# Performance work log

Measured on AMD Instinct MI355X. Metric: run time of the kernel, lower is better.

Reference implementation:

```python
"""One inference step of a conditioned hybrid decoder trunk (retention + GLA parallel head groups, SwiGLU FFN).

Each layer:
  mod = silu(c) @ w_ada + b_ada -> (shift1, scale1, gate1, shift2, scale2, gate2), one set per sequence
  h   = RMSNorm(x) * (1 + scale1) + shift1
  one combined input projection h @ w_in, columns split into
      retention group: q, k (4 heads x 128), v, output gate (4 heads x 128)
      GLA group      : q, k (4 heads x 64),  v, output gate (4 heads x 128), low-rank gate input (16)
  retention: rotary on q/k, fixed per-head decay gamma_h = 1 - 2^(-5-h), chunkwise-recurrent form
  GLA: per-token per-channel decay alpha_t = exp(logsigmoid(W2 W1 h + b) / 16), chunked form
  per-head RMSNorm, swish output gate, concat of both groups, one output projection
  x = x + gate1 * mix;  x = x + gate2 * SwiGLU(RMSNorm(x) * (1 + scale2) + shift2)
final RMSNorm.

Inputs:
  x_prompt  (BATCH, SEQ, D_MODEL), positions 0..SEQ-1, starting from zero state
  x_sample  (DEC_BATCH, DEC_SEQ, D_MODEL), positions PAST_LEN..PAST_LEN+DEC_SEQ-1
  state_ret (DEPTH, DEC_BATCH, RET_HEADS, RET_QK_DIM, RET_V_DIM)  retention state after PAST_LEN tokens
  state_gla (DEPTH, DEC_BATCH, GLA_HEADS, GLA_QK_DIM, GLA_V_DIM)  GLA state after PAST_LEN tokens
  c_prompt (BATCH, D_MODEL), c_sample (DEC_BATCH, D_MODEL)
  weights stacked with a leading DEPTH axis.
Returns the tuple:
  (y_prompt          (BATCH, SEQ, D_MODEL),
   y_sample          (DEC_BATCH, DEC_SEQ, D_MODEL),
   state_ret_prompt  (DEPTH, BATCH, RET_HEADS, RET_QK_DIM, RET_V_DIM),
   state_gla_prompt  (DEPTH, BATCH, GLA_HEADS, GLA_QK_DIM, GLA_V_DIM),
   state_ret_sample  (DEPTH, DEC_BATCH, RET_HEADS, RET_QK_DIM, RET_V_DIM),
   state_gla_sample  (DEPTH, DEC_BATCH, GLA_HEADS, GLA_QK_DIM, GLA_V_DIM))
"""
import jax, jax.numpy as jnp
from jax import lax
import numpy as np

D_MODEL = 1024
BATCH = 8
SEQ = 2048
DEPTH = 1
DEC_BATCH = 128
DEC_SEQ = 8
PAST_LEN = 16384

RET_HEADS = 4
RET_QK_DIM = 128
RET_V_DIM = D_MODEL // 2 // RET_HEADS
RET_WIDTH = RET_HEADS * RET_V_DIM
GLA_HEADS = 4
GLA_V_DIM = D_MODEL // 2 // GLA_HEADS
GLA_QK_DIM = GLA_V_DIM // 2
GLA_WIDTH = GLA_HEADS * GLA_V_DIM
GLA_GATE_RANK = 16
GLA_GATE_NORMALIZER = 16.0
MIX_WIDTH = RET_WIDTH + GLA_WIDTH
D_FF = -(-8 * D_MODEL // (3 * 256)) * 256
IN_SPLITS = (RET_HEADS * RET_QK_DIM, RET_HEADS * RET_QK_DIM, RET_WIDTH, RET_WIDTH,
             GLA_HEADS * GLA_QK_DIM, GLA_HEADS * GLA_QK_DIM, GLA_WIDTH, GLA_WIDTH, GLA_GATE_RANK)
IN_DIM = sum(IN_SPLITS)
RET_CHUNK = 128
GLA_CHUNK = 64
ROPE_BASE = 10000.0
EPS = 1e-6


def rmsnorm(x, gain):
    xf = x.astype(jnp.float32)
    y = xf * lax.rsqrt(jnp.mean(xf * xf, axis=-1, keepdims=True) + EPS)
    return (y * gain.astype(jnp.float32)).astype(x.dtype)


def rotary(x, pos):
    half = x.shape[-1] // 2
    inv = ROPE_BASE ** (-jnp.arange(half, dtype=jnp.float32) / half)
    ang = pos.astype(jnp.float32)[:, None] * inv[None, :]
    cos, sin = jnp.cos(ang), jnp.sin(ang)
    x1, x2 = x[..., :half], x[..., half:]
    return jnp.concatenate([x1 * cos - x2 * sin, x1 * sin + x2 * cos], axis=-1)


def to_chunks(a, chunk):
    B, H, L, d = a.shape
    return a.reshape(B, H, L // chunk, chunk, d).transpose(2, 0, 1, 3, 4)


def from_chunks(a):
    N, B, H, C, d = a.shape
    return a.transpose(1, 2, 0, 3, 4).reshape(B, H, N * C, d)


def retention_chunked(q, k, v, s0, log_gamma, chunk):
    """S_t = gamma S_{t-1} + k_t^T v_t, o_t = q_t S_t (exact chunkwise form).
    q,k: (B,H,L,dk) v: (B,H,L,dv) s0: (B,H,dk,dv) log_gamma: (H,)"""
    idx = jnp.arange(chunk, dtype=jnp.float32)
    lg = log_gamma[:, None]
    diff = idx[:, None] - idx[None, :]
    causal = diff >= 0
    decay_mat = jnp.where(causal[None], jnp.exp(lg[:, :, None] * jnp.where(causal, diff, 0.0)[None]), 0.0)
    q_dec = jnp.exp(lg * (idx + 1.0))[None, :, :, None]
    k_dec = jnp.exp(lg * (chunk - 1.0 - idx))[None, :, :, None]
    g_chunk = jnp.exp(log_gamma * chunk)[None, :, None, None]

    def step(s, inp):
        qi, ki, vi = inp
        att = jnp.einsum('bhid,bhjd->bhij', qi, ki) * decay_mat[None]
        o = jnp.einsum('bhij,bhjv->bhiv', att, vi) + jnp.einsum('bhid,bhdv->bhiv', qi * q_dec, s)
        s = s * g_chunk + jnp.einsum('bhjd,bhjv->bhdv', ki * k_dec, vi)
        return s, o

    s, o = lax.scan(step, s0, (to_chunks(q, chunk), to_chunks(k, chunk), to_chunks(v, chunk)))
    return from_chunks(o), s


def gla_chunked(q, k, v, g, s0, chunk):
    """S_t = diag(exp(g_t)) S_{t-1} + k_t^T v_t, o_t = q_t S_t (exact chunked form).
    q,k,g: (B,H,L,dk) with g <= 0, v: (B,H,L,dv), s0: (B,H,dk,dv)"""
    causal = jnp.tril(jnp.ones((chunk, chunk), dtype=bool))[None, None, :, :, None]

    def step(s, inp):
        qi, ki, vi, gi = inp
        b = jnp.cumsum(gi, axis=2)
        rel = jnp.where(causal, b[:, :, :, None, :] - b[:, :, None, :, :], -jnp.inf)
        att = jnp.einsum('bhid,bhjd,bhijd->bhij', qi, ki, jnp.exp(rel))
        o = jnp.einsum('bhij,bhjv->bhiv', att, vi) + jnp.einsum('bhid,bhdv->bhiv', qi * jnp.exp(b), s)
        b_last = b[:, :, -1:, :]
        s = s * jnp.exp(b_last[:, :, 0, :])[..., None] + jnp.einsum('bhjd,bhjv->bhdv', ki * jnp.exp(b_last - b), vi)
        return s, o

    s, o = lax.scan(step, s0, (to_chunks(q, chunk), to_chunks(k, chunk), to_chunks(v, chunk), to_chunks(g, chunk)))
    return from_chunks(o), s


def split_heads(a, n_heads):
    B, L, W = a.shape
    return a.reshape(B, L, n_heads, W // n_heads).transpose(0, 2, 1, 3).astype(jnp.float32)


def head_norm(o, gain):
    B, H, L, d = o.shape
    o = o.transpose(0, 2, 1, 3)
    o = o * lax.rsqrt(jnp.mean(o * o, axis=-1, keepdims=True) + EPS)
    return (o * gain.reshape(H, d).astype(jnp.float32)).reshape(B, L, H * d)


def hybrid_layer(x, c, s_ret, s_gla, pos, ret_chunk, gla_chunk,
                 w_ada, b_ada, mix_norm, w_in, w_gk_up, b_gk_up, ret_norm, gla_norm,
                 w_out, ffn_norm, w_gate_up, w_down):
    dt = x.dtype
    mod = jax.nn.silu(c) @ w_ada + b_ada
    sh1, sc1, gt1, sh2, sc2, gt2 = jnp.split(mod[:, None, :], 6, axis=-1)

    h = rmsnorm(x, mix_norm) * (1.0 + sc1) + sh1
    proj = h @ w_in
    cuts = [int(v) for v in np.cumsum(IN_SPLITS)[:-1]]
    q_r, k_r, v_r, g_r, q_g, k_g, v_g, g_g, lr = jnp.split(proj, cuts, axis=-1)

    q_r = rotary(split_heads(q_r, RET_HEADS), pos)
    k_r = rotary(split_heads(k_r, RET_HEADS), pos) * (RET_QK_DIM ** -0.5)
    log_gamma = jnp.log1p(-jnp.exp2(-5.0 - jnp.arange(RET_HEADS, dtype=jnp.float32)))
    o_r, s_ret_new = retention_chunked(q_r, k_r, split_heads(v_r, RET_HEADS),
                                       s_ret.astype(jnp.float32), log_gamma, ret_chunk)
    o_r = head_norm(o_r, ret_norm) * jax.nn.silu(g_r.astype(jnp.float32))

    gk = jax.nn.log_sigmoid((lr @ w_gk_up + b_gk_up).astype(jnp.float32)) / GLA_GATE_NORMALIZER
    q_g = split_heads(q_g, GLA_HEADS) * (GLA_QK_DIM ** -0.5)
    o_g, s_gla_new = gla_chunked(q_g, split_heads(k_g, GLA_HEADS), split_heads(v_g, GLA_HEADS),
                                 split_heads(gk, GLA_HEADS), s_gla.astype(jnp.float32), gla_chunk)
    o_g = head_norm(o_g, gla_norm) * jax.nn.silu(g_g.astype(jnp.float32))

    mix = jnp.concatenate([o_r, o_g], axis=-1).astype(dt) @ w_out
    x = x + gt1 * mix

    h2 = rmsnorm(x, ffn_norm) * (1.0 + sc2) + sh2
    a, b = jnp.split(h2 @ w_gate_up, 2, axis=-1)
    x = x + gt2 * ((jax.nn.silu(a) * b) @ w_down)
    return x, s_ret_new, s_gla_new


def setup_inputs(seed: int = 0) -> dict:
    key = jax.random.key(seed)
    ks = jax.random.split(key, 20)
    f32 = jnp.float32
    n = lambda k, shape, s: jax.random.normal(k, shape, f32) * s
    return {
        "x_prompt": n(ks[0], (BATCH, SEQ, D_MODEL), 1.0),
        "x_sample": n(ks[1], (DEC_BATCH, DEC_SEQ, D_MODEL), 1.0),
        "state_ret": n(ks[2], (DEPTH, DEC_BATCH, RET_HEADS, RET_QK_DIM, RET_V_DIM), 0.1),
        "state_gla": n(ks[3], (DEPTH, DEC_BATCH, GLA_HEADS, GLA_QK_DIM, GLA_V_DIM), 0.1),
        "c_prompt": n(ks[4], (BATCH, D_MODEL), 1.0),
        "c_sample": n(ks[5], (DEC_BATCH, D_MODEL), 1.0),
        "w_ada": n(ks[6], (DEPTH, D_MODEL, 6 * D_MODEL), 0.5 * D_MODEL ** -0.5),
        "b_ada": n(ks[7], (DEPTH, 6 * D_MODEL), 0.01),
        "mix_norm": 1.0 + n(ks[8], (DEPTH, D_MODEL), 0.02),
        "w_in": n(ks[9], (DEPTH, D_MODEL, IN_DIM), D_MODEL ** -0.5),
        "w_gk_up": n(ks[10], (DEPTH, GLA_GATE_RANK, GLA_HEADS * GLA_QK_DIM), GLA_GATE_RANK ** -0.5),
        "b_gk_up": n(ks[11], (DEPTH, GLA_HEADS * GLA_QK_DIM), 0.01),
        "ret_norm": 1.0 + n(ks[12], (DEPTH, RET_WIDTH), 0.02),
        "gla_norm": 1.0 + n(ks[13], (DEPTH, GLA_WIDTH), 0.02),
        "w_out": n(ks[14], (DEPTH, MIX_WIDTH, D_MODEL), MIX_WIDTH ** -0.5),
        "ffn_norm": 1.0 + n(ks[15], (DEPTH, D_MODEL), 0.02),
        "w_gate_up": n(ks[16], (DEPTH, D_MODEL, 2 * D_FF), D_MODEL ** -0.5),
        "w_down": n(ks[17], (DEPTH, D_FF, D_MODEL), D_FF ** -0.5),
        "final_norm": 1.0 + n(ks[18], (D_MODEL,), 0.02),
    }


def reference(x_prompt, x_sample, state_ret, state_gla, c_prompt, c_sample,
              w_ada, b_ada, mix_norm, w_in, w_gk_up, b_gk_up, ret_norm, gla_norm,
              w_out, ffn_norm, w_gate_up, w_down, final_norm):
    pos_prompt = jnp.arange(SEQ, dtype=jnp.int32)
    pos_sample = PAST_LEN + jnp.arange(DEC_SEQ, dtype=jnp.int32)
    L_p = x_prompt.shape[1]
    L_s = x_sample.shape[1]
    ret_chunk_p = min(RET_CHUNK, L_p)
    gla_chunk_p = min(GLA_CHUNK, L_p)
    zero_ret = jnp.zeros((x_prompt.shape[0], RET_HEADS, RET_QK_DIM, RET_V_DIM), jnp.float32)
    zero_gla = jnp.zeros((x_prompt.shape[0], GLA_HEADS, GLA_QK_DIM, GLA_V_DIM), jnp.float32)

    hp, hs = x_prompt, x_sample
    ret_p, gla_p, ret_s, gla_s = [], [], [], []
    for l in range(DEPTH):
        params = (w_ada[l], b_ada[l], mix_norm[l], w_in[l], w_gk_up[l], b_gk_up[l], ret_norm[l],
                  gla_norm[l], w_out[l], ffn_norm[l], w_gate_up[l], w_down[l])
        hp, sr, sg = hybrid_layer(hp, c_prompt, zero_ret, zero_gla, pos_prompt,
                                  ret_chunk_p, gla_chunk_p, *params)
        ret_p.append(sr)
        gla_p.append(sg)
        hs, sr, sg = hybrid_layer(hs, c_sample, state_ret[l], state_gla[l], pos_sample,
                                  L_s, L_s, *params)
        ret_s.append(sr)
        gla_s.append(sg)

    y_prompt = rmsnorm(hp, final_norm)
    y_sample = rmsnorm(hs, final_norm)
    state_ret_prompt = jnp.stack(ret_p)
    state_gla_prompt = jnp.stack(gla_p)
    state_ret_sample = jnp.stack(ret_s)
    state_gla_sample = jnp.stack(gla_s)
    return (y_prompt, y_sample, state_ret_prompt, state_gla_prompt, state_ret_sample, state_gla_sample)
```

## Files before the change

kernel.hip:

```cpp
#include <hip/hip_runtime.h>
#include <hip/hip_cooperative_groups.h>
#include <cstdio>
#include <cstdint>
namespace cg = cooperative_groups;

constexpr int NTOKP = 16384, NTOK = 17408, DM = 1024, NPROJ = 3840, DFF = 2816, MODW = 6144;
__device__ __forceinline__ int row_seq(int row) { return row < NTOKP ? (row >> 11) : 8 + ((row - NTOKP) >> 3); }
__device__ __forceinline__ int row_rope(int row) { return row < NTOKP ? (row & 2047) : 2048 + ((row - NTOKP) & 7); }
namespace pg8 {
#define PG8_LAS __attribute__((address_space(3)))
typedef unsigned short bf16_t;
typedef short bf16x8 __attribute__((ext_vector_type(8)));
typedef float f32x4 __attribute__((ext_vector_type(4)));
typedef unsigned u32x4 __attribute__((ext_vector_type(4)));
constexpr int BM = 256, BK = 64, HALF = 128, HTB = HALF * BK * 2  , STAGE_BYTES = 8 * HTB, NXCD = 8, WGM = 8;

__host__ __device__ __forceinline__ int lds_byte(int r, int c) { const int st = (r >> 4) * 2 + (c >> 5), rr = r & 15, cc = c & 31, ob = rr * 64 + cc * 2; return st * 1024 + (ob ^ (((ob >> 9) & 1) << 5)); }
__host__ __device__ __forceinline__ void stage_rc(int b, int& R, int& C) { const int st = b / 1024, sb = b % 1024, swz = sb ^ (((sb >> 9) & 1) << 5); R = (st >> 1) * 16 + swz / 64; C = (st & 1) * 32 + (swz % 64) / 2; }
__host__ __device__ __forceinline__ int perm32(int rho) { const int n = rho >> 4, i = rho & 15; return 8 * (i >> 2) + 4 * n + (i & 3); }

struct Unit { int pm, pn; };
struct Gemm { const bf16_t* A; const bf16_t* Bt; int M, N, K; };

struct StaticOrder {
    int nM, nN, nwg, G, c;
    __host__ __device__ void init(int M, int N, int G_, int c_) { nM = M / BM; nN = N / BM; nwg = nM * nN; G = G_; c = c_; }
    __host__ __device__ bool next(int i, Unit& u) const {
        const long L = (long)i * G + c; if (L >= nwg) return false;
        int wgid = (int)L; { const int q = nwg / NXCD, r = nwg % NXCD, xcd = wgid % NXCD, off = wgid / NXCD; wgid = (xcd < r ? xcd * (q + 1) : r * (q + 1) + (xcd - r) * q) + off; }
        const int nig = WGM * nN, gid = wgid / nig, fm = gid * WGM, gsz = (nM - fm) < WGM ? (nM - fm) : WGM;
        u.pm = fm + ((wgid % nig) % gsz); u.pn = (wgid % nig) / gsz; return true;
    }
    __device__ __forceinline__ void a_ready(const Unit&) const {}
    __device__ __forceinline__ void done(const Unit&) const {}
};

__device__ __forceinline__ unsigned cvt_pk_bf16(float lo, float hi) { unsigned r; asm volatile("v_cvt_pk_bf16_f32 %0, %1, %2" : "=v"(r) : "v"(lo), "v"(hi)); return r; }
struct EpiProj {
    static constexpr bool PERM = true, AFTER_DRAIN = false;
    bf16_t* O; const float* cs; const float* sn;
    __device__ __forceinline__ void operator()(const f32x4 (&acc)[2][2][4][2], const Unit& u, int wr, int wc, int fr, int fq) const {
        const int row0 = u.pm * BM + wr * 64 + fr;
        if (u.pn < 4) {
            const int hl = wc >> 1, f0 = 32 * (wc & 1) + 8 * fq;
            const float scale = (u.pn >= 2) ? 0.08838834764831845f : 1.0f;
            const int colbase = u.pn * 256 + hl * 128 + f0;
#pragma unroll
            for (int ai = 0; ai < 2; ++ai)
#pragma unroll
                for (int m = 0; m < 4; ++m) {
                    const int row = row0 + ai * HALF + m * 16; const int pr = row_rope(row);
                    const f32x4 c0 = *(const f32x4*)(cs + pr * 64 + f0), c1 = *(const f32x4*)(cs + pr * 64 + f0 + 4);
                    const f32x4 s0 = *(const f32x4*)(sn + pr * 64 + f0), s1 = *(const f32x4*)(sn + pr * 64 + f0 + 4);
                    const f32x4 x10 = acc[ai][0][m][0], x11 = acc[ai][0][m][1], x20 = acc[ai][1][m][0], x21 = acc[ai][1][m][1];
                    const f32x4 a0 = (x10 * c0 - x20 * s0) * scale, a1 = (x11 * c1 - x21 * s1) * scale;
                    const f32x4 b0 = (x10 * s0 + x20 * c0) * scale, b1 = (x11 * s1 + x21 * c1) * scale;
                    bf16_t* rowp = O + (size_t)row * NPROJ + colbase;
                    u32x4 w; w.x = cvt_pk_bf16(a0[0], a0[1]); w.y = cvt_pk_bf16(a0[2], a0[3]); w.z = cvt_pk_bf16(a1[0], a1[1]); w.w = cvt_pk_bf16(a1[2], a1[3]);
                    *(u32x4*)rowp = w;
                    w.x = cvt_pk_bf16(b0[0], b0[1]); w.y = cvt_pk_bf16(b0[2], b0[3]); w.z = cvt_pk_bf16(b1[0], b1[1]); w.w = cvt_pk_bf16(b1[2], b1[3]);
                    *(u32x4*)(rowp + 64) = w;
                }
        } else {
            const float sc = (u.pn == 8) ? 0.125f : 1.0f;
            const int col0 = u.pn * BM + wc * 32 + 8 * fq;
#pragma unroll
            for (int ai = 0; ai < 2; ++ai)
#pragma unroll
                for (int m = 0; m < 4; ++m) { bf16_t* rowp = O + (size_t)(row0 + ai * HALF + m * 16) * NPROJ + col0;
#pragma unroll
                    for (int bj = 0; bj < 2; ++bj) { const f32x4 v0 = acc[ai][bj][m][0] * sc, v1 = acc[ai][bj][m][1] * sc;
                        u32x4 w; w.x = cvt_pk_bf16(v0[0], v0[1]); w.y = cvt_pk_bf16(v0[2], v0[3]); w.z = cvt_pk_bf16(v1[0], v1[1]); w.w = cvt_pk_bf16(v1[2], v1[3]);
                        *(u32x4*)(rowp + bj * HALF) = w; } }
        }
    }
};
struct EpiRes {
    static constexpr bool PERM = false, AFTER_DRAIN = false;
    const float* base_p; const float* base_s; float* out; const float* gate;
    __device__ __forceinline__ void operator()(const f32x4 (&acc)[2][2][4][2], const Unit& u, int wr, int wc, int fr, int fq) const {
        const int row0 = u.pm * BM + wr * 64 + fr, col0 = u.pn * BM + wc * 32 + 4 * fq;
#pragma unroll
        for (int ai = 0; ai < 2; ++ai)
#pragma unroll
            for (int m = 0; m < 4; ++m) {
                const int row = row0 + ai * HALF + m * 16;
                const float* brow = row < NTOKP ? base_p + (size_t)row * DM : base_s + (size_t)(row - NTOKP) * DM;
                const float* g = gate + (size_t)row_seq(row) * MODW;
                float* orow = out + (size_t)row * DM;
#pragma unroll
                for (int bj = 0; bj < 2; ++bj)
#pragma unroll
                    for (int n = 0; n < 2; ++n) { const int c = col0 + bj * HALF + n * 16;
                        const f32x4 bv = *(const f32x4*)(brow + c), gv = *(const f32x4*)(g + c);
                        *(f32x4*)(orow + c) = bv + gv * acc[ai][bj][m][n]; }
            }
    }
};
struct EpiSwiGLU {
    static constexpr bool PERM = true, AFTER_DRAIN = false;
    bf16_t* O;
    __device__ __forceinline__ void operator()(const f32x4 (&acc)[2][2][4][2], const Unit& u, int wr, int wc, int fr, int fq) const {
        const int row0 = u.pm * BM + wr * 64 + fr, col0 = u.pn * HALF + wc * 32 + 8 * fq;
#pragma unroll
        for (int ai = 0; ai < 2; ++ai)
#pragma unroll
            for (int m = 0; m < 4; ++m) {
                float v[8];
#pragma unroll
                for (int n = 0; n < 2; ++n)
#pragma unroll
                    for (int e = 0; e < 4; ++e) { const float a = acc[ai][0][m][n][e], b = acc[ai][1][m][n][e];
                        v[n * 4 + e] = a * __builtin_amdgcn_rcpf(1.0f + __expf(-a)) * b; }
                u32x4 w; w.x = cvt_pk_bf16(v[0], v[1]); w.y = cvt_pk_bf16(v[2], v[3]); w.z = cvt_pk_bf16(v[4], v[5]); w.w = cvt_pk_bf16(v[6], v[7]);
                *(u32x4*)(O + (size_t)(row0 + ai * HALF + m * 16) * DFF + col0) = w;
            }
    }
};

template <class Epi, class Sched, bool ALIGN_EPI = false, bool SP2 = false>
__device__ __forceinline__ void gemm_phase(PG8_LAS unsigned char* lds, const Gemm g, const Sched& S, const Epi& E) {
    const int tid = threadIdx.x, wid = __builtin_amdgcn_readfirstlane(tid >> 6), lane = tid & 63, wr = wid >> 2, wc = wid & 3, fr = lane & 15, fq = lane >> 4;
    const int K = g.K, nt = K / BK;
    unsigned voffA[2], voffB[2];
#pragma unroll
    for (int i = 0; i < 2; ++i) { int R, C; stage_rc(tid * 16 + i * 8192, R, C); const int Rb = Epi::PERM ? ((R & ~31) + perm32(R & 31)) : R;
        voffA[i] = (unsigned)(R * K + C) * 2u; voffB[i] = (unsigned)(Rb * K + C) * 2u; }
    const size_t kstep = (size_t)(BK * 2);
    const size_t hstep = (size_t)HALF * K * 2;
    const size_t tstep = 2 * hstep;
    const unsigned ldsw = (unsigned)wid * 1024u;
    const int aoff = lds_byte(wr * 64 + fr, fq * 8), boff = lds_byte(wc * 32 + fr, fq * 8);
#define PG8_SA(b, h) (((b) * 2 + (h)) * HTB)
#define PG8_SB(b, h) ((4 + (b) * 2 + (h)) * HTB)
#define PG8_STAGE(bufoff, gbase, voff) do { _Pragma("unroll") for (int _i = 0; _i < 2; ++_i) \
        __builtin_amdgcn_global_load_lds((const unsigned*)((const char*)(gbase) + (voff)[_i]), (PG8_LAS unsigned*)(lds + (bufoff) + ldsw + _i * 8192), 16, 0, 0); } while (0)
#define PG8_LDA(dst, b, h) do { _Pragma("unroll") for (int m = 0; m < 4; ++m) _Pragma("unroll") for (int k = 0; k < 2; ++k) dst[m][k] = *(const PG8_LAS bf16x8*)(lds + PG8_SA(b, h) + aoff + m * 2048 + k * 1024); } while (0)
#define PG8_LDB(dst, b, h) do { _Pragma("unroll") for (int n = 0; n < 2; ++n) _Pragma("unroll") for (int k = 0; k < 2; ++k) dst[n][k] = *(const PG8_LAS bf16x8*)(lds + PG8_SB(b, h) + boff + n * 2048 + k * 1024); } while (0)
#define PG8_MMA(ai, bj, At, Bt) do { __builtin_amdgcn_s_setprio(1); _Pragma("unroll") for (int m = 0; m < 4; ++m) _Pragma("unroll") for (int n = 0; n < 2; ++n) _Pragma("unroll") for (int k = 0; k < 2; ++k) \
        acc[ai][bj][m][n] = __builtin_amdgcn_mfma_f32_16x16x32_bf16(Bt[n][k], At[m][k], acc[ai][bj][m][n], 0, 0, 0); __builtin_amdgcn_s_setprio(0); } while (0)
#define PG8_WAIT_V(n) asm volatile("s_waitcnt vmcnt(" #n ")" ::: "memory")
#define PG8_WAIT_L(n) asm volatile("s_waitcnt lgkmcnt(" #n ")" ::: "memory")
#define PG8_BAR __builtin_amdgcn_s_barrier()
#define PG8_SCHED __builtin_amdgcn_sched_barrier(0)
    Unit cur, nxt; int ui = 0;
    if (!S.next(0, cur)) return;
    f32x4 acc[2][2][4][2];
#pragma unroll
    for (int a = 0; a < 2; ++a)
#pragma unroll
        for (int b = 0; b < 2; ++b)
#pragma unroll
            for (int m = 0; m < 4; ++m)
#pragma unroll
                for (int n = 0; n < 2; ++n) acc[a][b][m][n] = (f32x4){0.f, 0.f, 0.f, 0.f};
    bf16x8 At[4][2], B0[2][2], B1[2][2];
    const char* cA = (const char*)g.A + (size_t)cur.pm * tstep; const char* cB = (const char*)g.Bt + (size_t)cur.pn * tstep;
    S.a_ready(cur);
    if constexpr (SP2) {
        PG8_STAGE(PG8_SB(0, 0), cB, voffB); PG8_STAGE(PG8_SB(0, 1), cB + hstep, voffB); PG8_STAGE(PG8_SA(0, 0), cA, voffA); PG8_STAGE(PG8_SA(0, 1), cA + hstep, voffA);
        if (wr == 1) PG8_BAR;
        PG8_WAIT_V(2); PG8_BAR;
        PG8_STAGE(PG8_SB(1, 0), cB + kstep, voffB); PG8_STAGE(PG8_SA(1, 0), cA + kstep, voffA); PG8_STAGE(PG8_SB(1, 1), cB + hstep + kstep, voffB);
        PG8_WAIT_V(6); PG8_BAR;
    } else {
        PG8_STAGE(PG8_SB(0, 0), cB, voffB); PG8_STAGE(PG8_SA(0, 0), cA, voffA); PG8_STAGE(PG8_SB(0, 1), cB + hstep, voffB); PG8_STAGE(PG8_SA(0, 1), cA + hstep, voffA);
        if (wr == 1) PG8_BAR;
        PG8_WAIT_V(4); PG8_BAR;
        PG8_STAGE(PG8_SB(1, 0), cB + kstep, voffB); PG8_STAGE(PG8_SA(1, 0), cA + kstep, voffA); PG8_STAGE(PG8_SB(1, 1), cB + hstep + kstep, voffB);
        PG8_WAIT_V(6); PG8_BAR;
    }
    for (;;) {
        const bool has_next = S.next(ui + 1, nxt);
        const char* nA = has_next ? (const char*)g.A + (size_t)nxt.pm * tstep : cA; const char* nB = has_next ? (const char*)g.Bt + (size_t)nxt.pn * tstep : cB;
        for (int t = 0; t < nt; t += 2) {
            const bool last = (t == nt - 2);
            const char* a1 = cA + (size_t)(t + 1) * kstep;
            const char* a2 = last ? nA : cA + (size_t)(t + 2) * kstep; const char* b2 = last ? nB : cB + (size_t)(t + 2) * kstep;
            const char* a3 = a2 + kstep; const char* b3 = b2 + kstep;
            if (last && has_next) S.a_ready(nxt);
            if constexpr (SP2) {
            PG8_LDB(B0, 0, 0); PG8_LDB(B1, 0, 1); PG8_SCHED; PG8_LDA(At, 0, 0); PG8_STAGE(PG8_SA(1, 1), a1 + hstep, voffA);
            PG8_WAIT_V(8); PG8_WAIT_L(0); PG8_BAR; PG8_MMA(0, 0, At, B0); PG8_MMA(0, 1, At, B1); PG8_BAR; PG8_SCHED;
            PG8_LDA(At, 0, 1); PG8_STAGE(PG8_SB(0, 0), b2, voffB); PG8_STAGE(PG8_SB(0, 1), b2 + hstep, voffB); PG8_STAGE(PG8_SA(0, 0), a2, voffA);
            PG8_WAIT_V(8); PG8_WAIT_L(0); PG8_BAR; PG8_MMA(1, 0, At, B0); PG8_MMA(1, 1, At, B1); PG8_BAR; PG8_SCHED;
            PG8_LDB(B0, 1, 0); PG8_LDB(B1, 1, 1); PG8_SCHED; PG8_LDA(At, 1, 0); PG8_STAGE(PG8_SA(0, 1), a2 + hstep, voffA);
            PG8_WAIT_V(8); PG8_WAIT_L(0); PG8_BAR; PG8_MMA(0, 0, At, B0); PG8_MMA(0, 1, At, B1); PG8_BAR; PG8_SCHED;
            PG8_LDA(At, 1, 1); PG8_STAGE(PG8_SB(1, 0), b3, voffB); PG8_STAGE(PG8_SB(1, 1), b3 + hstep, voffB); PG8_STAGE(PG8_SA(1, 0), a3, voffA);
            PG8_WAIT_V(8); PG8_WAIT_L(0); PG8_BAR; PG8_MMA(1, 0, At, B0); PG8_MMA(1, 1, At, B1); PG8_BAR; PG8_SCHED;
            } else {
            PG8_LDB(B0, 0, 0); PG8_SCHED; PG8_LDA(At, 0, 0); PG8_STAGE(PG8_SA(1, 1), a1 + hstep, voffA);
            PG8_WAIT_L(8); PG8_BAR; PG8_WAIT_L(0); PG8_MMA(0, 0, At, B0); PG8_BAR; PG8_SCHED;
            PG8_LDB(B1, 0, 1); PG8_STAGE(PG8_SB(0, 0), b2, voffB);
            PG8_BAR; PG8_WAIT_L(0); PG8_MMA(0, 1, At, B1); PG8_BAR;
            PG8_LDA(At, 0, 1); PG8_STAGE(PG8_SA(0, 0), a2, voffA);
            PG8_BAR; PG8_WAIT_L(0); PG8_MMA(1, 0, At, B0); PG8_BAR; PG8_SCHED;
            PG8_STAGE(PG8_SB(0, 1), b2 + hstep, voffB);
            PG8_WAIT_V(6); PG8_BAR; PG8_MMA(1, 1, At, B1); PG8_BAR;
            PG8_LDB(B0, 1, 0); PG8_SCHED; PG8_LDA(At, 1, 0); PG8_STAGE(PG8_SA(0, 1), a2 + hstep, voffA);
            PG8_WAIT_L(8); PG8_BAR; PG8_WAIT_L(0); PG8_MMA(0, 0, At, B0); PG8_BAR; PG8_SCHED;
            PG8_LDB(B1, 1, 1); PG8_STAGE(PG8_SB(1, 0), b3, voffB);
            PG8_BAR; PG8_WAIT_L(0); PG8_MMA(0, 1, At, B1); PG8_BAR;
            PG8_LDA(At, 1, 1); PG8_STAGE(PG8_SA(1, 0), a3, voffA);
            PG8_BAR; PG8_WAIT_L(0); PG8_MMA(1, 0, At, B0); PG8_BAR; PG8_SCHED;
            PG8_STAGE(PG8_SB(1, 1), b3 + hstep, voffB);
            PG8_WAIT_V(6); PG8_BAR; PG8_MMA(1, 1, At, B1); PG8_BAR;
            }
        }
        if constexpr (ALIGN_EPI) { if (wr == 0) PG8_BAR; }
        if constexpr (!Epi::AFTER_DRAIN) { E(acc, cur, wr, wc, fr, fq); S.done(cur); }
        if (!has_next) break;
#pragma unroll
        for (int a = 0; a < 2; ++a)
#pragma unroll
            for (int b = 0; b < 2; ++b)
#pragma unroll
                for (int m = 0; m < 4; ++m)
#pragma unroll
                    for (int n = 0; n < 2; ++n) acc[a][b][m][n] = (f32x4){0.f, 0.f, 0.f, 0.f};
        cur = nxt; cA = nA; cB = nB; ++ui;
        if constexpr (ALIGN_EPI) { if (wr == 1) PG8_BAR; }
    }
    PG8_WAIT_V(0);
    if constexpr (!ALIGN_EPI) { if (wr == 0) PG8_BAR; }
    PG8_BAR;
    if constexpr (Epi::AFTER_DRAIN) { E.fused(acc, cur, wr, wc, fr, fq, lds, wid, lane); S.done(cur); }
#undef PG8_SA
#undef PG8_SB
#undef PG8_STAGE
#undef PG8_LDA
#undef PG8_LDB
#undef PG8_MMA
#undef PG8_WAIT_V
#undef PG8_WAIT_L
#undef PG8_BAR
#undef PG8_SCHED
}
}
#define LAS __attribute__((address_space(3)))
typedef unsigned short bf16;
typedef unsigned v4u __attribute__((ext_vector_type(4)));
typedef unsigned v2u __attribute__((ext_vector_type(2)));
typedef float f32x4 __attribute__((ext_vector_type(4)));
typedef short bf16x8 __attribute__((ext_vector_type(8)));
constexpr int NTHR = 512;
constexpr int LDS_BYTES = 147456;
constexpr size_t MiB = 1u << 20;
constexpr size_t WS_WIN = 1 * MiB, WS_WOUT = 9 * MiB, WS_WGU = 11 * MiB, WS_WDN = 22 * MiB, WS_MOD = 28 * MiB, WS_ROPE = 32 * MiB;
constexpr size_t WS_H = 34 * MiB, WS_MIX = 68 * MiB, WS_PROJ = 102 * MiB, WS_END = 230 * MiB;
constexpr size_t WS_SRET = WS_H, WS_SGLA = WS_H + 16 * MiB, WS_HID = WS_PROJ;
constexpr int ROPE_ROWS = 2056;
constexpr int C_QR = 0, C_KR = 512, C_VR = 1024, C_GR = 1536, C_QG = 2048, C_KG = 2304, C_VG = 2560, C_GG = 3072, C_LR = 3584;
constexpr size_t O_Y = 0, O_SRP = (size_t)NTOK * DM, O_SGP = O_SRP + 8 * 4 * 128 * 128, O_SRS = O_SGP + 8 * 4 * 64 * 128, O_SGS = O_SRS + (size_t)128 * 4 * 128 * 128;

__device__ __forceinline__ float bf2f(unsigned h) { return __uint_as_float(h << 16); }
__device__ __forceinline__ unsigned pk2(float lo, float hi) { return pg8::cvt_pk_bf16(lo, hi); }
__device__ __forceinline__ bf16 f2bf(float f) { unsigned u = __float_as_uint(f); return (bf16)((u + 0x7fffu + ((u >> 16) & 1u)) >> 16); }
__device__ __forceinline__ float wave_sum(float v) {
#pragma unroll
    for (int o = 32; o >= 1; o >>= 1) v += __shfl_xor(v, o);
    return v;
}
__device__ __forceinline__ float silu_f(float a) { return a * __builtin_amdgcn_rcpf(1.0f + __expf(-a)); }
__device__ __forceinline__ float logsig16(float z) { return (fminf(z, 0.f) - __logf(1.0f + __expf(-fabsf(z)))) * 0.0625f; }
__device__ __forceinline__ bf16x8 frag(const LAS bf16* base, int row, int kofs, int ls) { return *(const LAS bf16x8*)(base + row * ls + kofs); }
#define MFMA16(a, b, c) __builtin_amdgcn_mfma_f32_16x16x32_bf16((a), (b), (c), 0, 0, 0)

template <int R, int C8> __device__ __forceinline__ void tile_g2l(const bf16* g, size_t gp, LAS bf16* l, int ls) {
    for (int idx = threadIdx.x; idx < R * C8; idx += NTHR) { const int r = idx / C8, c = idx % C8;
        const v4u v = *(const v4u*)(g + (size_t)r * gp + c * 8); *(LAS v4u*)(l + r * ls + c * 8) = v; }
}
template <int J, int V8> __device__ __forceinline__ void tile_g2l_T(const bf16* g, size_t gp, LAS bf16* l, int ls) {
    for (int idx = threadIdx.x; idx < V8 * (J / 2); idx += NTHR) { const int v8 = idx / (J / 2), jp = idx % (J / 2);
        const v4u a = *(const v4u*)(g + (size_t)(2 * jp) * gp + v8 * 8), b = *(const v4u*)(g + (size_t)(2 * jp + 1) * gp + v8 * 8);
#pragma unroll
        for (int e = 0; e < 4; ++e) {
            *(LAS unsigned*)(l + (v8 * 8 + 2 * e) * ls + 2 * jp) = (a[e] & 0xffffu) | (b[e] << 16);
            *(LAS unsigned*)(l + (v8 * 8 + 2 * e + 1) * ls + 2 * jp) = (a[e] >> 16) | (b[e] & 0xffff0000u);
        }
    }
}

struct Frame {
    const float *x_p, *x_s, *st_ret, *st_gla, *c_p, *c_s, *w_ada, *b_ada, *mix_norm, *w_in, *w_gk, *b_gk, *ret_norm, *gla_norm, *w_out, *ffn_norm, *w_gu, *w_dn, *fin_norm;
    float* out; unsigned char* ws;
    bf16 *WIN, *WOUT, *WGU, *WDN, *H, *MIX, *PROJ, *HID, *SRET, *SGLA; float *MOD, *RC, *RS;
};

__device__ __forceinline__ void p0_transpose_item(const float* W, int ldw, bf16* WT, int K, int kind, int item, LAS float* scr) {
    const int t = threadIdx.x, nkt = K / 256, nt = item / nkt, kt = item % nkt, r0 = nt * 64;
    int src0 = r0, valid = 64;
    if (kind == 0) { if (r0 < 1024) { const int pn = r0 >> 8, within = r0 & 255, bj = within >> 7, hl = (within & 127) >> 6; src0 = pn * 256 + hl * 128 + bj * 64; }
                     else { valid = 3600 - r0; valid = valid < 0 ? 0 : (valid > 64 ? 64 : valid); } }
    else if (kind == 1) { const int pn = r0 >> 8, within = r0 & 255, bj = within >> 7, idx = within & 127; src0 = bj * DFF + pn * 128 + idx; }
    const int c4 = (t & 15) * 4;
    f32x4 v[8];
#pragma unroll
    for (int i = 0; i < 8; ++i) { const int kk = (t >> 4) + 32 * i; v[i] = (f32x4){0.f, 0.f, 0.f, 0.f};
        if (c4 < valid) v[i] = __builtin_nontemporal_load((const f32x4*)(W + (size_t)(kt * 256 + kk) * ldw + src0 + c4)); }
#pragma unroll
    for (int i = 0; i < 8; ++i) { const int kk = (t >> 4) + 32 * i;
        scr[(c4 + 0) * 264 + kk] = v[i][0]; scr[(c4 + 1) * 264 + kk] = v[i][1]; scr[(c4 + 2) * 264 + kk] = v[i][2]; scr[(c4 + 3) * 264 + kk] = v[i][3]; }
    __syncthreads();
#pragma unroll
    for (int i = 0; i < 4; ++i) { const int c = t + NTHR * i, n = c >> 5, k8 = (c & 31) * 8;
        const f32x4 a = *(const LAS f32x4*)(scr + n * 264 + k8), b = *(const LAS f32x4*)(scr + n * 264 + k8 + 4);
        v4u w; w.x = pk2(a[0], a[1]); w.y = pk2(a[2], a[3]); w.z = pk2(b[0], b[1]); w.w = pk2(b[2], b[3]);
        *(v4u*)(WT + (size_t)(r0 + n) * K + kt * 256 + k8) = w; }
    __syncthreads();
}
__device__ __forceinline__ void p0_mod_slab(const Frame& F, int slab, LAS float* red) {
    const int t = threadIdx.x, lane = t & 63, w = __builtin_amdgcn_readfirstlane(t >> 6), l15 = lane & 15, quad = lane >> 4;
    f32x4 acc[9][2];
#pragma unroll
    for (int rt = 0; rt < 9; ++rt) { acc[rt][0] = (f32x4){0.f, 0.f, 0.f, 0.f}; acc[rt][1] = acc[rt][0]; }
#pragma unroll 1
    for (int ks = 0; ks < 4; ++ks) {
        const int k0 = w * 128 + ks * 32 + quad * 8;
        bf16x8 bfr[2];
#pragma unroll
        for (int ct = 0; ct < 2; ++ct) { const float* wp = F.w_ada + (size_t)k0 * MODW + slab * 32 + ct * 16 + l15; v4u p;
            p.x = pk2(__builtin_nontemporal_load(wp), __builtin_nontemporal_load(wp + MODW)); p.y = pk2(__builtin_nontemporal_load(wp + 2 * MODW), __builtin_nontemporal_load(wp + 3 * MODW));
            p.z = pk2(__builtin_nontemporal_load(wp + 4 * MODW), __builtin_nontemporal_load(wp + 5 * MODW)); p.w = pk2(__builtin_nontemporal_load(wp + 6 * MODW), __builtin_nontemporal_load(wp + 7 * MODW));
            bfr[ct] = __builtin_bit_cast(bf16x8, p); }
#pragma unroll
        for (int rt = 0; rt < 9; ++rt) { const int row = rt * 16 + l15; v4u p = (v4u){0u, 0u, 0u, 0u};
            if (row < 136) { const float* cp = (row < 8 ? F.c_p + row * DM : F.c_s + (row - 8) * DM) + k0; const f32x4 x0 = *(const f32x4*)cp, x1 = *(const f32x4*)(cp + 4);
                p.x = pk2(silu_f(x0[0]), silu_f(x0[1])); p.y = pk2(silu_f(x0[2]), silu_f(x0[3])); p.z = pk2(silu_f(x1[0]), silu_f(x1[1])); p.w = pk2(silu_f(x1[2]), silu_f(x1[3])); }
            const bf16x8 afr = __builtin_bit_cast(bf16x8, p);
            acc[rt][0] = MFMA16(afr, bfr[0], acc[rt][0]); acc[rt][1] = MFMA16(afr, bfr[1], acc[rt][1]); }
    }
    for (int ww = 0; ww < 8; ++ww) {
        if (w == ww) {
#pragma unroll
            for (int rt = 0; rt < 9; ++rt)
#pragma unroll
                for (int ct = 0; ct < 2; ++ct) { LAS f32x4* p = (LAS f32x4*)(red + (rt * 2 + ct) * 256 + lane * 4); if (ww == 0) *p = acc[rt][ct]; else *p = *p + acc[rt][ct]; }
        }
        __syncthreads();
    }
    for (int i = t; i < 18 * 256; i += NTHR) { const int tile = i >> 8, ln = (i >> 2) & 63, r = i & 3, rt = tile >> 1, ct = tile & 1;
        const int row = rt * 16 + (ln >> 4) * 4 + r, col = slab * 32 + ct * 16 + (ln & 15);
        if (row < 136) F.MOD[(size_t)row * MODW + col] = red[i] + F.b_ada[col]; }
    __syncthreads();
}
__device__ __forceinline__ void p0_prologue(const Frame& F, LAS unsigned char* lds) {
    const int G = gridDim.x, bx = blockIdx.x;
    LAS float* scr = (LAS float*)lds;
    for (int idx = bx * NTHR + threadIdx.x; idx < ROPE_ROWS * 64; idx += G * NTHR) { const int p = idx >> 6, j = idx & 63; const int pos = p < 2048 ? p : 16384 + (p - 2048);
        const float inv = (float)exp2(-(double)j * (13.287712379549449 / 64.0)); const float ang = (float)pos * inv;
        double rev = (double)ang * 0.15915494309189535; rev -= __builtin_rint(rev); const float fr = (float)rev;
        F.RC[idx] = __builtin_amdgcn_cosf(fr); F.RS[idx] = __builtin_amdgcn_sinf(fr); }
    for (int s = bx; s < 192; s += G) p0_mod_slab(F, s, scr);
    constexpr int N_IN = 60 * 4, N_OUT = 16 * 4, N_GU = 88 * 4, N_DN = 16 * 11;
    for (int it = (bx + G - (192 % G)) % G; it < N_IN + N_OUT + N_GU + N_DN; it += G) {
        if (it < N_IN) p0_transpose_item(F.w_in, 3600, F.WIN, DM, 0, it, scr);
        else if (it < N_IN + N_OUT) p0_transpose_item(F.w_out, DM, F.WOUT, DM, 2, it - N_IN, scr);
        else if (it < N_IN + N_OUT + N_GU) p0_transpose_item(F.w_gu, 2 * DFF, F.WGU, DM, 1, it - N_IN - N_OUT, scr);
        else p0_transpose_item(F.w_dn, DM, F.WDN, DFF, 2, it - N_IN - N_OUT - N_GU, scr);
    }
}
template <bool MODULATE> __device__ __forceinline__ void norm_phase(const float* xp, const float* xs, const float* gain, const float* mod, int shi, int sci, bf16* H, float* Y) {
    const int lane = threadIdx.x & 63, gw = blockIdx.x * 8 + (threadIdx.x >> 6), nw = gridDim.x * 8;
    f32x4 g[4];
#pragma unroll
    for (int i = 0; i < 4; ++i) g[i] = *(const f32x4*)(gain + 4 * lane + 256 * i);
    for (int row = gw; row < NTOK; row += nw) {
        const float* x = row < NTOKP ? xp + (size_t)row * DM : xs + (size_t)(row - NTOKP) * DM;
        f32x4 v[4]; float ss = 0.f;
#pragma unroll
        for (int i = 0; i < 4; ++i) { v[i] = *(const f32x4*)(x + 4 * lane + 256 * i); ss += v[i][0] * v[i][0] + v[i][1] * v[i][1] + v[i][2] * v[i][2] + v[i][3] * v[i][3]; }
        ss = wave_sum(ss);
        const float rstd = rsqrtf(ss * (1.0f / DM) + 1e-6f);
        if (MODULATE) {
            const float* m = mod + (size_t)row_seq(row) * MODW;
#pragma unroll
            for (int i = 0; i < 4; ++i) { const int c = 4 * lane + 256 * i;
                const f32x4 sc = *(const f32x4*)(m + sci * DM + c), sh = *(const f32x4*)(m + shi * DM + c);
                const f32x4 o = v[i] * rstd * g[i] * (sc + 1.0f) + sh;
                v2u w; w.x = pk2(o[0], o[1]); w.y = pk2(o[2], o[3]); *(v2u*)(H + (size_t)row * DM + c) = w; }
        } else {
#pragma unroll
            for (int i = 0; i < 4; ++i) { const int c = 4 * lane + 256 * i; *(f32x4*)(Y + (size_t)row * DM + c) = v[i] * rstd * g[i]; }
        }
    }
}
__device__ __forceinline__ void ret_pass1(const Frame& F, int item, LAS unsigned char* lds) {
    const int b = item >> 4, h = (item >> 2) & 3, s = item & 3;
    const int t = threadIdx.x, lane = t & 63, w = __builtin_amdgcn_readfirstlane(t >> 6), l15 = lane & 15, quad = lane >> 4;
    LAS bf16* Kt = (LAS bf16*)lds;
    LAS bf16* Vt = Kt + 128 * 136;
    const float lg2 = log1pf(-exp2f(-5.0f - (float)h)) * 1.4426950408889634f;
    const float gC = exp2f(lg2 * 128.0f);
    f32x4 acc[2]; acc[0] = (f32x4){0.f, 0.f, 0.f, 0.f}; acc[1] = acc[0];
    for (int n = 0; n < 16; ++n) {
        const bf16* kg = F.PROJ + (size_t)(b * 2048 + n * 128) * NPROJ + C_KR + h * 128;
        const bf16* vg = F.PROJ + (size_t)(b * 2048 + n * 128) * NPROJ + C_VR + h * 128 + s * 32;
        for (int idx = t; idx < 1024; idx += NTHR) { const int d8 = idx >> 6, jp = idx & 63;
            const v4u a = *(const v4u*)(kg + (size_t)(2 * jp) * NPROJ + d8 * 8), bb = *(const v4u*)(kg + (size_t)(2 * jp + 1) * NPROJ + d8 * 8);
            const float da = __builtin_amdgcn_exp2f(lg2 * (float)(127 - 2 * jp)), db = __builtin_amdgcn_exp2f(lg2 * (float)(126 - 2 * jp));
#pragma unroll
            for (int e = 0; e < 4; ++e) {
                *(LAS unsigned*)(Kt + (d8 * 8 + 2 * e) * 136 + 2 * jp) = pk2(bf2f(a[e] & 0xffffu) * da, bf2f(bb[e] & 0xffffu) * db);
                *(LAS unsigned*)(Kt + (d8 * 8 + 2 * e + 1) * 136 + 2 * jp) = pk2(bf2f(a[e] >> 16) * da, bf2f(bb[e] >> 16) * db);
            } }
        tile_g2l_T<128, 4>(vg, NPROJ, Vt, 136);
        { bf16* sp = F.SRET + (size_t)((b * 4 + h) * 16 + n) * 16384;
#pragma unroll
          for (int vt = 0; vt < 2; ++vt)
#pragma unroll
              for (int r = 0; r < 4; ++r) sp[(s * 32 + 16 * vt + quad * 4 + r) * 128 + 16 * w + l15] = f2bf(acc[vt][r]); }
        __syncthreads();
#pragma unroll
        for (int vt = 0; vt < 2; ++vt) { acc[vt] = acc[vt] * gC;
#pragma unroll
            for (int ks = 0; ks < 4; ++ks) acc[vt] = MFMA16(frag(Vt, 16 * vt + l15, ks * 32 + quad * 8, 136), frag(Kt, 16 * w + l15, ks * 32 + quad * 8, 136), acc[vt]); }
        __syncthreads();
    }
    float* so = F.out + O_SRP + (size_t)(b * 4 + h) * 16384;
#pragma unroll
    for (int vt = 0; vt < 2; ++vt)
#pragma unroll
        for (int r = 0; r < 4; ++r) so[(16 * w + l15) * 128 + s * 32 + 16 * vt + quad * 4 + r] = acc[vt][r];
}
__device__ __forceinline__ void gla_gk_cumsum(const Frame& F, int h, size_t row0, LAS float* bcum, LAS float* lrs, LAS float* tot) {
    const int t = threadIdx.x, dcol = t & 63, jg = t >> 6;
    if (t < 128) { const int j = t >> 1, hf = t & 1; const v4u v = *(const v4u*)(F.PROJ + (row0 + j) * NPROJ + C_LR + hf * 8);
#pragma unroll
        for (int e = 0; e < 4; ++e) { lrs[j * 16 + hf * 8 + 2 * e] = bf2f(v[e] & 0xffffu); lrs[j * 16 + hf * 8 + 2 * e + 1] = bf2f(v[e] >> 16); } }
    float w2[16];
#pragma unroll
    for (int r = 0; r < 16; ++r) w2[r] = F.w_gk[r * 256 + h * 64 + dcol];
    const float bias = F.b_gk[h * 64 + dcol];
    __syncthreads();
    float gl[8]; float run = 0.f;
#pragma unroll
    for (int i = 0; i < 8; ++i) { float z = bias;
#pragma unroll
        for (int r4 = 0; r4 < 4; ++r4) { const f32x4 l = *(const LAS f32x4*)(lrs + (jg * 8 + i) * 16 + r4 * 4); z += l[0] * w2[r4 * 4] + l[1] * w2[r4 * 4 + 1] + l[2] * w2[r4 * 4 + 2] + l[3] * w2[r4 * 4 + 3]; }
        run += logsig16(z); gl[i] = run; }
    tot[jg * 64 + dcol] = run;
    __syncthreads();
    float pre = 0.f;
#pragma unroll
    for (int q = 0; q < 8; ++q) { const float v = tot[q * 64 + dcol]; pre += (q < jg) ? v : 0.f; }
#pragma unroll
    for (int i = 0; i < 8; ++i) bcum[(jg * 8 + i) * 64 + dcol] = pre + gl[i];
    __syncthreads();
}
__device__ __forceinline__ void gla_pass1(const Frame& F, int item, LAS unsigned char* lds) {
    const int b = item >> 4, h = (item >> 2) & 3, s = item & 3;
    const int t = threadIdx.x, lane = t & 63, w = __builtin_amdgcn_readfirstlane(t >> 6), l15 = lane & 15, quad = lane >> 4;
    LAS bf16* Kt = (LAS bf16*)lds;
    LAS bf16* Vt = Kt + 64 * 72;
    LAS float* bcum = (LAS float*)(lds + 16384);
    LAS float* lrs = bcum + 4096;
    LAS float* tot = lrs + 1024;
    const int vt = w >> 2, dt = w & 3;
    f32x4 acc = (f32x4){0.f, 0.f, 0.f, 0.f};
    for (int n = 0; n < 32; ++n) {
        const size_t row0 = (size_t)b * 2048 + n * 64;
        gla_gk_cumsum(F, h, row0, bcum, lrs, tot);
        if (t < 256) { const int d8 = t >> 5, jp = t & 31;
            const bf16* kg = F.PROJ + row0 * NPROJ + C_KG + h * 64 + d8 * 8;
            const v4u a = *(const v4u*)(kg + (size_t)(2 * jp) * NPROJ), bb = *(const v4u*)(kg + (size_t)(2 * jp + 1) * NPROJ);
#pragma unroll
            for (int e = 0; e < 4; ++e) {
                const int d0 = d8 * 8 + 2 * e;
                const float bl0 = bcum[63 * 64 + d0], bl1 = bcum[63 * 64 + d0 + 1];
                const float ea0 = __expf(bl0 - bcum[(2 * jp) * 64 + d0]), eb0 = __expf(bl0 - bcum[(2 * jp + 1) * 64 + d0]);
                const float ea1 = __expf(bl1 - bcum[(2 * jp) * 64 + d0 + 1]), eb1 = __expf(bl1 - bcum[(2 * jp + 1) * 64 + d0 + 1]);
                *(LAS unsigned*)(Kt + d0 * 72 + 2 * jp) = pk2(bf2f(a[e] & 0xffffu) * ea0, bf2f(bb[e] & 0xffffu) * eb0);
                *(LAS unsigned*)(Kt + (d0 + 1) * 72 + 2 * jp) = pk2(bf2f(a[e] >> 16) * ea1, bf2f(bb[e] >> 16) * eb1);
            } }
        else if (t < 384) { const int u = t - 256, v8 = u >> 5, jp = u & 31;
            const bf16* vg = F.PROJ + row0 * NPROJ + C_VG + h * 128 + s * 32 + v8 * 8;
            const v4u a = *(const v4u*)(vg + (size_t)(2 * jp) * NPROJ), bb = *(const v4u*)(vg + (size_t)(2 * jp + 1) * NPROJ);
#pragma unroll
            for (int e = 0; e < 4; ++e) {
                *(LAS unsigned*)(Vt + (v8 * 8 + 2 * e) * 72 + 2 * jp) = (a[e] & 0xffffu) | (bb[e] << 16);
                *(LAS unsigned*)(Vt + (v8 * 8 + 2 * e + 1) * 72 + 2 * jp) = (a[e] >> 16) | (bb[e] & 0xffff0000u);
            } }
        { bf16* sp = F.SGLA + (size_t)((b * 4 + h) * 32 + n) * 8192;
#pragma unroll
          for (int r = 0; r < 4; ++r) sp[(s * 32 + 16 * vt + quad * 4 + r) * 64 + 16 * dt + l15] = f2bf(acc[r]); }
        __syncthreads();
        acc = acc * __expf(bcum[63 * 64 + 16 * dt + l15]);
#pragma unroll
        for (int ks = 0; ks < 2; ++ks) acc = MFMA16(frag(Vt, 16 * vt + l15, ks * 32 + quad * 8, 72), frag(Kt, 16 * dt + l15, ks * 32 + quad * 8, 72), acc);
    }
    float* so = F.out + O_SGP + (size_t)(b * 4 + h) * 8192;
#pragma unroll
    for (int r = 0; r < 4; ++r) so[(16 * dt + l15) * 128 + s * 32 + 16 * vt + quad * 4 + r] = acc[r];
    __syncthreads();
}
template <int DK, bool GLA> __device__ __forceinline__ void sample_item(const Frame& F, int bs, int h, LAS unsigned char* lds) {
    const int t = threadIdx.x, lane = t & 63, w = t >> 6;
    LAS float* qs = (LAS float*)lds;
    LAS float* ks = qs + 8 * DK;
    LAS float* dc = ks + 8 * DK;
    LAS float* vs = dc + 8 * DK;
    LAS float* part = vs + 8 * 128;
    LAS float* lrs = part + 4 * 8 * 128;
    const size_t row0 = (size_t)NTOKP + bs * 8;
    const int qcol = GLA ? C_QG + h * 64 : C_QR + h * 128, kcol = GLA ? C_KG + h * 64 : C_KR + h * 128;
    const int vcol = GLA ? C_VG + h * 128 : C_VR + h * 128, gcol = GLA ? C_GG + h * 128 : C_GR + h * 128;
    for (int idx = t; idx < 8 * DK; idx += NTHR) { const int tok = idx / DK, d = idx % DK;
        qs[idx] = bf2f(F.PROJ[(row0 + tok) * NPROJ + qcol + d]); ks[idx] = bf2f(F.PROJ[(row0 + tok) * NPROJ + kcol + d]); }
    for (int idx = t; idx < 8 * 128; idx += NTHR) { const int tok = idx >> 7, v = idx & 127; vs[idx] = bf2f(F.PROJ[(row0 + tok) * NPROJ + vcol + v]); }
    if (GLA) { if (t < 128) lrs[t] = bf2f(F.PROJ[(row0 + (t >> 4)) * NPROJ + C_LR + (t & 15)]); }
    __syncthreads();
    if (GLA) { const int tok = t >> 6, d = t & 63; float z = F.b_gk[h * 64 + d];
#pragma unroll
        for (int r = 0; r < 16; ++r) z += lrs[tok * 16 + r] * F.w_gk[r * 256 + h * 64 + d];
        dc[t] = __expf(logsig16(z));
        __syncthreads(); }
    constexpr int DPT = DK / 4;
    const int v = t & 127, dq = t >> 7, d0 = dq * DPT;
    const float* S0 = (GLA ? F.st_gla : F.st_ret) + (size_t)(bs * 4 + h) * DK * 128;
    float* So = F.out + (GLA ? O_SGS : O_SRS) + (size_t)(bs * 4 + h) * DK * 128;
    float S[DPT];
#pragma unroll
    for (int i = 0; i < DPT; ++i) S[i] = S0[(d0 + i) * 128 + v];
    const float gam = 1.0f - exp2f(-5.0f - (float)h);
#pragma unroll
    for (int tok = 0; tok < 8; ++tok) { const float vv = vs[tok * 128 + v]; float po = 0.f;
#pragma unroll
        for (int i4 = 0; i4 < DPT; i4 += 4) {
            const f32x4 kk = *(const LAS f32x4*)(ks + tok * DK + d0 + i4), qq = *(const LAS f32x4*)(qs + tok * DK + d0 + i4);
            f32x4 dd = (f32x4){gam, gam, gam, gam}; if (GLA) dd = *(const LAS f32x4*)(dc + tok * DK + d0 + i4);
#pragma unroll
            for (int e = 0; e < 4; ++e) { S[i4 + e] = dd[e] * S[i4 + e] + kk[e] * vv; po += qq[e] * S[i4 + e]; } }
        part[(dq * 8 + tok) * 128 + v] = po; }
#pragma unroll
    for (int i = 0; i < DPT; ++i) So[(d0 + i) * 128 + v] = S[i];
    __syncthreads();
    { const int tok = w; const size_t row = row0 + tok; const float* gain = (GLA ? F.gla_norm : F.ret_norm) + h * 128;
      float o[2];
#pragma unroll
      for (int q = 0; q < 2; ++q) { const int vv = lane + 64 * q; o[q] = part[(0 * 8 + tok) * 128 + vv] + part[(1 * 8 + tok) * 128 + vv] + part[(2 * 8 + tok) * 128 + vv] + part[(3 * 8 + tok) * 128 + vv]; }
      const float ss = wave_sum(o[0] * o[0] + o[1] * o[1]);
      const float rstd = rsqrtf(ss * (1.0f / 128.0f) + 1e-6f);
#pragma unroll
      for (int q = 0; q < 2; ++q) { const int vv = lane + 64 * q; const float g = bf2f(F.PROJ[row * NPROJ + gcol + vv]);
          F.MIX[row * DM + (GLA ? 512 : 0) + h * 128 + vv] = f2bf(o[q] * rstd * gain[vv] * silu_f(g)); } }
    __syncthreads();
}
__device__ __forceinline__ void ret_pass2(const Frame& F, int item, LAS unsigned char* lds) {
    const int b = item >> 6, h = (item >> 4) & 3, n = item & 15;
    const int t = threadIdx.x, lane = t & 63, w = __builtin_amdgcn_readfirstlane(t >> 6), l15 = lane & 15, quad = lane >> 4;
    LAS bf16* Qs = (LAS bf16*)lds; LAS bf16* Ks = Qs + 128 * 136; LAS bf16* Vt = Ks + 128 * 136; LAS bf16* St = Vt + 128 * 136;
    const size_t row0 = (size_t)b * 2048 + n * 128;
    tile_g2l<128, 16>(F.PROJ + row0 * NPROJ + C_QR + h * 128, NPROJ, Qs, 136);
    tile_g2l<128, 16>(F.PROJ + row0 * NPROJ + C_KR + h * 128, NPROJ, Ks, 136);
    tile_g2l<128, 16>(F.SRET + (size_t)((b * 4 + h) * 16 + n) * 16384, 128, St, 136);
    tile_g2l_T<128, 16>(F.PROJ + row0 * NPROJ + C_VR + h * 128, NPROJ, Vt, 136);
    __syncthreads();
    const float lg2 = log1pf(-exp2f(-5.0f - (float)h)) * 1.4426950408889634f;
    const int i0 = 16 * w;
    bf16x8 qa[4];
#pragma unroll
    for (int ks = 0; ks < 4; ++ks) qa[ks] = frag(Qs, i0 + l15, ks * 32 + quad * 8, 136);
    f32x4 acc[8];
#pragma unroll
    for (int vt = 0; vt < 8; ++vt) { acc[vt] = (f32x4){0.f, 0.f, 0.f, 0.f};
#pragma unroll
        for (int ks = 0; ks < 4; ++ks) acc[vt] = MFMA16(qa[ks], frag(St, 16 * vt + l15, ks * 32 + quad * 8, 136), acc[vt]); }
    { f32x4 sc;
#pragma unroll
      for (int r = 0; r < 4; ++r) sc[r] = __builtin_amdgcn_exp2f(lg2 * (float)(i0 + quad * 4 + r + 1));
#pragma unroll
      for (int vt = 0; vt < 8; ++vt) acc[vt] = acc[vt] * sc; }
    LAS bf16* At = Qs + i0 * 136;
    asm volatile("s_waitcnt lgkmcnt(0)" ::: "memory");
    const int njt = (w | 1) + 1;
    for (int jt = 0; jt < njt; ++jt) {
        f32x4 sv = (f32x4){0.f, 0.f, 0.f, 0.f};
        if (jt <= w) {
#pragma unroll
            for (int ks = 0; ks < 4; ++ks) sv = MFMA16(qa[ks], frag(Ks, 16 * jt + l15, ks * 32 + quad * 8, 136), sv); }
#pragma unroll
        for (int r = 0; r < 4; ++r) { const int diff = (i0 + quad * 4 + r) - (16 * jt + l15);
            const float val = diff >= 0 ? sv[r] * __builtin_amdgcn_exp2f(lg2 * (float)diff) : 0.f;
            At[(quad * 4 + r) * 136 + 16 * jt + l15] = f2bf(val); }
    }
    asm volatile("s_waitcnt lgkmcnt(0)" ::: "memory");
    const int nks = (w >> 1) + 1;
    for (int ks = 0; ks < nks; ++ks) { const bf16x8 aa = frag(At, l15, ks * 32 + quad * 8, 136);
#pragma unroll
        for (int vt = 0; vt < 8; ++vt) acc[vt] = MFMA16(aa, frag(Vt, 16 * vt + l15, ks * 32 + quad * 8, 136), acc[vt]); }
    f32x4 ss = (f32x4){0.f, 0.f, 0.f, 0.f};
#pragma unroll
    for (int vt = 0; vt < 8; ++vt) ss += acc[vt] * acc[vt];
#pragma unroll
    for (int r = 0; r < 4; ++r) { float v = ss[r]; v += __shfl_xor(v, 1); v += __shfl_xor(v, 2); v += __shfl_xor(v, 4); v += __shfl_xor(v, 8); ss[r] = rsqrtf(v * (1.0f / 128.0f) + 1e-6f); }
#pragma unroll
    for (int vt = 0; vt < 8; ++vt) { const int col = h * 128 + 16 * vt + l15; const float gn = F.ret_norm[col];
#pragma unroll
        for (int r = 0; r < 4; ++r) { const size_t row = row0 + i0 + quad * 4 + r; const float g = bf2f(F.PROJ[row * NPROJ + C_GR + col]);
            F.MIX[row * DM + col] = f2bf(acc[vt][r] * ss[r] * gn * silu_f(g)); } }
    __syncthreads();
}
__device__ __forceinline__ void gla_pass2(const Frame& F, int item, LAS unsigned char* lds) {
    const int b = item >> 7, h = (item >> 5) & 3, n = item & 31;
    const int t = threadIdx.x, lane = t & 63, w = __builtin_amdgcn_readfirstlane(t >> 6), l15 = lane & 15, quad = lane >> 4;
    LAS bf16* Qs = (LAS bf16*)lds;
    LAS bf16* Ks = Qs + 64 * 72;
    LAS bf16* Vt = Ks + 64 * 72;
    LAS bf16* St = Vt + 128 * 72;
    LAS bf16* Aw = St + 128 * 72;
    LAS float* bcum = (LAS float*)(lds + 73728);
    LAS float* lrs = bcum + 4096;
    LAS float* tot = lrs + 1024;
    LAS float* ssx = tot + 512;
    const size_t row0 = (size_t)b * 2048 + n * 64;
    tile_g2l_T<64, 16>(F.PROJ + row0 * NPROJ + C_VG + h * 128, NPROJ, Vt, 72);
    tile_g2l<128, 8>(F.SGLA + (size_t)((b * 4 + h) * 32 + n) * 8192, 64, St, 72);
    gla_gk_cumsum(F, h, row0, bcum, lrs, tot);
    { const int i = t >> 3, d8 = (t & 7) * 8;
      const v4u q = *(const v4u*)(F.PROJ + (row0 + i) * NPROJ + C_QG + h * 64 + d8), k = *(const v4u*)(F.PROJ + (row0 + i) * NPROJ + C_KG + h * 64 + d8);
      const f32x4 b0 = *(const LAS f32x4*)(bcum + i * 64 + d8), b1 = *(const LAS f32x4*)(bcum + i * 64 + d8 + 4);
      v4u qo, ko;
#pragma unroll
      for (int e = 0; e < 4; ++e) { const float ba = e < 2 ? b0[2 * e] : b1[2 * e - 4], bb = e < 2 ? b0[2 * e + 1] : b1[2 * e - 3];
          const float ea = __expf(ba), eb = __expf(bb);
          qo[e] = pk2(bf2f(q[e] & 0xffffu) * ea, bf2f(q[e] >> 16) * eb);
          ko[e] = pk2(bf2f(k[e] & 0xffffu) * __builtin_amdgcn_rcpf(ea), bf2f(k[e] >> 16) * __builtin_amdgcn_rcpf(eb)); }
      *(LAS v4u*)(Qs + i * 72 + d8) = qo; *(LAS v4u*)(Ks + i * 72 + d8) = ko; }
    __syncthreads();
    const int rt = w & 3, vh = w >> 2, i0 = 16 * rt;
    bf16x8 qa[2];
#pragma unroll
    for (int ks = 0; ks < 2; ++ks) qa[ks] = frag(Qs, i0 + l15, ks * 32 + quad * 8, 72);
    f32x4 acc[4];
#pragma unroll
    for (int v4 = 0; v4 < 4; ++v4) { acc[v4] = (f32x4){0.f, 0.f, 0.f, 0.f};
#pragma unroll
        for (int ks = 0; ks < 2; ++ks) acc[v4] = MFMA16(qa[ks], frag(St, 16 * (vh * 4 + v4) + l15, ks * 32 + quad * 8, 72), acc[v4]); }
    LAS bf16* At = Aw + w * 16 * 72;
    const int njt = (rt | 1) + 1;
    for (int jt = 0; jt < njt; ++jt) {
        f32x4 sv = (f32x4){0.f, 0.f, 0.f, 0.f};
        if (jt <= rt) {
#pragma unroll
            for (int ks = 0; ks < 2; ++ks) sv = MFMA16(qa[ks], frag(Ks, 16 * jt + l15, ks * 32 + quad * 8, 72), sv); }
#pragma unroll
        for (int r = 0; r < 4; ++r) { const int diff = (i0 + quad * 4 + r) - (16 * jt + l15);
            At[(quad * 4 + r) * 72 + 16 * jt + l15] = f2bf(diff >= 0 ? sv[r] : 0.f); }
    }
    asm volatile("s_waitcnt lgkmcnt(0)" ::: "memory");
    const int nks = (rt >> 1) + 1;
    for (int ks = 0; ks < nks; ++ks) { const bf16x8 aa = frag(At, l15, ks * 32 + quad * 8, 72);
#pragma unroll
        for (int v4 = 0; v4 < 4; ++v4) acc[v4] = MFMA16(aa, frag(Vt, 16 * (vh * 4 + v4) + l15, ks * 32 + quad * 8, 72), acc[v4]); }
    f32x4 ss = (f32x4){0.f, 0.f, 0.f, 0.f};
#pragma unroll
    for (int v4 = 0; v4 < 4; ++v4) ss += acc[v4] * acc[v4];
#pragma unroll
    for (int r = 0; r < 4; ++r) { float v = ss[r]; v += __shfl_xor(v, 1); v += __shfl_xor(v, 2); v += __shfl_xor(v, 4); v += __shfl_xor(v, 8); ss[r] = v; }
    if (l15 == 0) { ssx[w * 16 + quad * 4 + 0] = ss[0]; ssx[w * 16 + quad * 4 + 1] = ss[1]; ssx[w * 16 + quad * 4 + 2] = ss[2]; ssx[w * 16 + quad * 4 + 3] = ss[3]; }
    __syncthreads();
#pragma unroll
    for (int r = 0; r < 4; ++r) ss[r] = rsqrtf((ssx[w * 16 + quad * 4 + r] + ssx[(w ^ 4) * 16 + quad * 4 + r]) * (1.0f / 128.0f) + 1e-6f);
#pragma unroll
    for (int v4 = 0; v4 < 4; ++v4) { const int hv = h * 128 + 16 * (vh * 4 + v4) + l15; const float gn = F.gla_norm[hv];
#pragma unroll
        for (int r = 0; r < 4; ++r) { const size_t row = row0 + i0 + quad * 4 + r; const float g = bf2f(F.PROJ[row * NPROJ + C_GG + hv]);
            F.MIX[row * DM + 512 + hv] = f2bf(acc[v4][r] * ss[r] * gn * silu_f(g)); } }
    __syncthreads();
}
#define XB_TMO      128
#define XB_XCNT(j)  (256  + 64 * (j))
#define XB_XSUB(j)  (1280 + 64 * (j))
#define XB_XGEN(j)  (2304 + 64 * (j))
#define XB_TOP      3328
#define XB_TOPGEN   3392
#define XCD_BAR_WORDS 3456
#define XB_SPIN_CAP (1u << 18)

__device__ __forceinline__ unsigned xb_ld(unsigned* p)              { return __hip_atomic_load(p, __ATOMIC_RELAXED, __HIP_MEMORY_SCOPE_AGENT); }
__device__ __forceinline__ unsigned xb_add(unsigned* p, unsigned v) { return __hip_atomic_fetch_add(p, v, __ATOMIC_RELAXED, __HIP_MEMORY_SCOPE_AGENT); }
__device__ __forceinline__ unsigned xb_xcc_id() { return (unsigned)__builtin_amdgcn_s_getreg((3 << 11) | 20) & 0xFu; }
#define XB_SPIN(cond, bar) do { unsigned _sp = 0; while (cond) { __builtin_amdgcn_s_sleep(1); \
    if ((++_sp & 255u) == 0u) { if (xb_ld(&(bar)[XB_TMO])) break; if (_sp > XB_SPIN_CAP) { atomicAdd(&(bar)[XB_TMO], 1u); break; } } } } while (0)

struct XcdBarrier {
    unsigned* bar; unsigned x;
    volatile LAS unsigned* st;
};

__device__ __forceinline__ XcdBarrier xcd_barrier_post(unsigned* bar, volatile LAS unsigned* st) {
    XcdBarrier b; b.bar = bar; b.x = xb_xcc_id(); b.st = st;
    if (threadIdx.x == 0) (void)xb_add(&bar[XB_XCNT(b.x)], 1u);
    return b;
}
__device__ __forceinline__ void xcd_barrier_complete(unsigned* bar, unsigned x, unsigned& nloc, unsigned& nx) {
    const unsigned G = gridDim.x * gridDim.y * gridDim.z;
    unsigned sum, cnt, mine, sp = 0u;
    for (;;) {
        sum = 0u; cnt = 0u; mine = 0u;
#pragma unroll
        for (unsigned j = 0; j < 16; ++j) { const unsigned c = xb_ld(&bar[XB_XCNT(j)]); sum += c; cnt += (c > 0u) ? 1u : 0u; mine = (j == x) ? c : mine; }
        if (sum == G) break;
        __builtin_amdgcn_s_sleep(1);
        if ((++sp & 255u) == 0u) { if (xb_ld(&bar[XB_TMO])) break; if (sp > XB_SPIN_CAP) { atomicAdd(&bar[XB_TMO], 1u); break; } }
    }
    nloc = mine > 0u ? mine : 1u; nx = cnt > 0u ? cnt : 1u;
}

__device__ __forceinline__ void xcd_barrier(const XcdBarrier& b) {
    asm volatile("s_waitcnt vmcnt(0)" ::: "memory");
    __syncthreads();
    if (threadIdx.x == 0) {
        unsigned* bar = b.bar;
        __builtin_amdgcn_s_waitcnt(0);
        unsigned nloc = b.st[0], nx = b.st[1];
        if (nloc == 0u) { xcd_barrier_complete(bar, b.x, nloc, nx); b.st[0] = nloc; b.st[1] = nx; }
        const unsigned old = xb_add(&bar[XB_XSUB(b.x)], 1u);
        const unsigned gen = old / nloc;
        if (old + 1u == (gen + 1u) * nloc) {
            __builtin_amdgcn_fence(__ATOMIC_RELEASE, "agent");
            asm volatile("s_waitcnt vmcnt(0)" ::: "memory");
            const unsigned og = xb_add(&bar[XB_TOP], 1u);
            const unsigned tg = og / nx;
            if (og + 1u == (tg + 1u) * nx) xb_add(&bar[XB_TOPGEN], 1u);
            else XB_SPIN(xb_ld(&bar[XB_TOPGEN]) == tg, bar);
            __builtin_amdgcn_fence(__ATOMIC_ACQUIRE, "agent");
            xb_add(&bar[XB_XGEN(b.x)], 1u);
            asm volatile("s_waitcnt vmcnt(0)" ::: "memory");
        } else {
            XB_SPIN(xb_ld(&bar[XB_XGEN(b.x)]) == gen, bar);
            __builtin_amdgcn_fence(__ATOMIC_ACQUIRE, "agent");
            asm volatile("s_waitcnt vmcnt(0)" ::: "memory");
        }
    }
    __syncthreads();
}
#ifndef MK_N_LAUNCHES
#define MK_N_LAUNCHES 1
#endif
constexpr int N_PHASES = 10;
#ifndef PROBE_PH
#define PROBE_PH (-1)
#define PROBE_REPS 1
#endif
struct Args { const float* in[19]; float* out; unsigned char* ws; int ph_lo, ph_hi; };
__global__ void __launch_bounds__(NTHR, 2) hybrid_fwd(Args a) {
    extern __shared__ __attribute__((aligned(16))) unsigned char lds_raw[];
    LAS unsigned char* lds = (LAS unsigned char*)lds_raw;
    cg::grid_group grid = cg::this_grid();
    if (a.ph_lo < 0) grid.sync();
    volatile LAS unsigned* misc = (volatile LAS unsigned*)(lds + LDS_BYTES - 64);
    if (threadIdx.x < 2) misc[threadIdx.x] = 0u;
    __syncthreads();
    XcdBarrier bar = xcd_barrier_post((unsigned*)a.ws, misc);
    Frame F;
    F.x_p = a.in[0]; F.x_s = a.in[1]; F.st_ret = a.in[2]; F.st_gla = a.in[3]; F.c_p = a.in[4]; F.c_s = a.in[5]; F.w_ada = a.in[6]; F.b_ada = a.in[7]; F.mix_norm = a.in[8];
    F.w_in = a.in[9]; F.w_gk = a.in[10]; F.b_gk = a.in[11]; F.ret_norm = a.in[12]; F.gla_norm = a.in[13]; F.w_out = a.in[14]; F.ffn_norm = a.in[15]; F.w_gu = a.in[16];
    F.w_dn = a.in[17]; F.fin_norm = a.in[18]; F.out = a.out; F.ws = a.ws;
    F.WIN = (bf16*)(a.ws + WS_WIN); F.WOUT = (bf16*)(a.ws + WS_WOUT); F.WGU = (bf16*)(a.ws + WS_WGU); F.WDN = (bf16*)(a.ws + WS_WDN);
    F.H = (bf16*)(a.ws + WS_H); F.MIX = (bf16*)(a.ws + WS_MIX); F.PROJ = (bf16*)(a.ws + WS_PROJ); F.HID = (bf16*)(a.ws + WS_HID);
    F.SRET = (bf16*)(a.ws + WS_SRET); F.SGLA = (bf16*)(a.ws + WS_SGLA);
    F.MOD = (float*)(a.ws + WS_MOD); F.RC = (float*)(a.ws + WS_ROPE); F.RS = F.RC + ROPE_ROWS * 64;
    const int G = gridDim.x, bx = blockIdx.x, lo = a.ph_lo, hi = a.ph_hi;
#define IN(k) (lo <= (k) && (k) < hi)
#define SEAM(k) do { if (IN(k) && IN((k) + 1)) xcd_barrier(bar); } while (0)
#define RUN(k, BODY) do { if (IN(k)) { for (int rep = 0; rep < ((PROBE_PH == (k)) ? PROBE_REPS : 1); ++rep) { if (rep) xcd_barrier(bar); BODY; } } SEAM(k); } while (0)
#define PH0 p0_prologue(F, lds)
#define PH1 norm_phase<true>(F.x_p, F.x_s, F.mix_norm, F.MOD, 0, 1, F.H, nullptr)
#define PH2 { pg8::Gemm g{F.H, F.WIN, NTOK, NPROJ, DM}; pg8::StaticOrder S; S.init(NTOK, NPROJ, G, bx); pg8::EpiProj E{F.PROJ, F.RC, F.RS}; \
        pg8::gemm_phase<pg8::EpiProj, pg8::StaticOrder, true, true>(lds, g, S, E); }
#define PH3 { for (int it = bx; it < 256; it += G) { if (it < 128) ret_pass1(F, it, lds); else gla_pass1(F, it - 128, lds); } \
        for (int j = bx; j < 1024; j += G) { if (j < 512) sample_item<128, false>(F, j >> 2, j & 3, lds); else sample_item<64, true>(F, (j - 512) >> 2, j & 3, lds); } }
#define PH4 { for (int it = bx; it < 1536; it += G) { if (it < 512) ret_pass2(F, it, lds); else gla_pass2(F, it - 512, lds); } }
#define PH5 { pg8::Gemm g{F.MIX, F.WOUT, NTOK, DM, DM}; pg8::StaticOrder S; S.init(NTOK, DM, G, bx); pg8::EpiRes E{F.x_p, F.x_s, F.out, F.MOD + 2 * DM}; \
        pg8::gemm_phase<pg8::EpiRes, pg8::StaticOrder, true, true>(lds, g, S, E); }
#define PH6 norm_phase<true>(F.out, F.out + (size_t)NTOKP * DM, F.ffn_norm, F.MOD, 3, 4, F.H, nullptr)
#define PH7 { pg8::Gemm g{F.H, F.WGU, NTOK, 2 * DFF, DM}; pg8::StaticOrder S; S.init(NTOK, 2 * DFF, G, bx); pg8::EpiSwiGLU E{F.HID}; \
        pg8::gemm_phase<pg8::EpiSwiGLU, pg8::StaticOrder, true, true>(lds, g, S, E); }
#define PH8 { pg8::Gemm g{F.HID, F.WDN, NTOK, DM, DFF}; pg8::StaticOrder S; S.init(NTOK, DM, G, bx); pg8::EpiRes E{F.out, F.out + (size_t)NTOKP * DM, F.out, F.MOD + 5 * DM}; \
        pg8::gemm_phase<pg8::EpiRes, pg8::StaticOrder, true, true>(lds, g, S, E); }
#define PH9 norm_phase<false>(F.out, F.out + (size_t)NTOKP * DM, F.fin_norm, nullptr, 0, 0, nullptr, F.out)
    RUN(0, PH0); RUN(1, PH1);
#ifdef PROBE_SYNCS
    for (int i = 0; i < PROBE_SYNCS; ++i) xcd_barrier(bar);
#endif
    RUN(2, PH2); RUN(3, PH3); RUN(4, PH4); RUN(5, PH5); RUN(6, PH6); RUN(7, PH7); RUN(8, PH8); RUN(9, PH9);
}

extern "C" void kernel_launch(void* const* d_in, const int* in_sizes, int n_in, void* d_out, int out_size, void* d_ws, size_t ws_size, hipStream_t stream) {
    static int grid = 0;
    if (grid == 0) {
        int dev = 0, cus = 0, per_cu = 0;
        if (n_in != 19 || ws_size < WS_END) { fprintf(stderr, "kernel_launch: unexpected n_in %d / ws %zu\n", n_in, ws_size); grid = -1; return; }
        (void)hipGetDevice(&dev);
        (void)hipDeviceGetAttribute(&cus, hipDeviceAttributeMultiprocessorCount, dev);
        (void)hipFuncSetAttribute((const void*)hybrid_fwd, hipFuncAttributeMaxDynamicSharedMemorySize, LDS_BYTES);
        (void)hipOccupancyMaxActiveBlocksPerMultiprocessor(&per_cu, (const void*)hybrid_fwd, NTHR, LDS_BYTES);
        if (per_cu < 1) { fprintf(stderr, "kernel_launch: occupancy query reports %d blocks per CU\n", per_cu); grid = -1; return; }
        grid = cus;
        if (grid > 256) grid = 256;
    }
    if (grid < 0) return;
    (void)hipMemsetAsync(d_ws, 0, XCD_BAR_WORDS * 4, stream);
    Args a{};
    for (int i = 0; i < 19; ++i) a.in[i] = (const float*)d_in[i];
    a.out = (float*)d_out; a.ws = (unsigned char*)d_ws;
#if MK_N_LAUNCHES == 1
    a.ph_lo = 0; a.ph_hi = N_PHASES;
    void* args[] = {&a};
    hipError_t e = hipLaunchCooperativeKernel((void*)hybrid_fwd, dim3(grid), dim3(NTHR), args, LDS_BYTES, stream);
    if (e != hipSuccess) fprintf(stderr, "cooperative launch failed: %s (grid %d)\n", hipGetErrorString(e), grid);
#else
    for (int p = 0; p < N_PHASES; ++p) { a.ph_lo = p; a.ph_hi = p + 1; hipLaunchKernelGGL(hybrid_fwd, dim3(grid), dim3(NTHR), LDS_BYTES, stream, a); }
#endif
}
```

Baseline: 921.8 us.

## Parallelize chunk-state recurrence via per-chunk updates plus scan, split-K decode GEMM tails

```diff
diff --git a/kernel.hip b/kernel.hip
--- a/kernel.hip
+++ b/kernel.hip
@@ -19,17 +19,17 @@
 __host__ __device__ __forceinline__ void stage_rc(int b, int& R, int& C) { const int st = b / 1024, sb = b % 1024, swz = sb ^ (((sb >> 9) & 1) << 5); R = (st >> 1) * 16 + swz / 64; C = (st & 1) * 32 + (swz % 64) / 2; }
 __host__ __device__ __forceinline__ int perm32(int rho) { const int n = rho >> 4, i = rho & 15; return 8 * (i >> 2) + 4 * n + (i & 3); }
 
-struct Unit { int pm, pn; };
+struct Unit { int pm, pn, k0, nt; };
 struct Gemm { const bf16_t* A; const bf16_t* Bt; int M, N, K; };
 
 struct StaticOrder {
-    int nM, nN, nwg, G, c;
-    __host__ __device__ void init(int M, int N, int G_, int c_) { nM = M / BM; nN = N / BM; nwg = nM * nN; G = G_; c = c_; }
+    int nM, nN, nwg, G, c, ntk;
+    __host__ __device__ void init(int M, int N, int G_, int c_, int K_) { nM = M / BM; nN = N / BM; nwg = nM * nN; G = G_; c = c_; ntk = K_ / BK; }
     __host__ __device__ bool next(int i, Unit& u) const {
         const long L = (long)i * G + c; if (L >= nwg) return false;
         int wgid = (int)L; { const int q = nwg / NXCD, r = nwg % NXCD, xcd = wgid % NXCD, off = wgid / NXCD; wgid = (xcd < r ? xcd * (q + 1) : r * (q + 1) + (xcd - r) * q) + off; }
         const int nig = WGM * nN, gid = wgid / nig, fm = gid * WGM, gsz = (nM - fm) < WGM ? (nM - fm) : WGM;
-        u.pm = fm + ((wgid % nig) % gsz); u.pn = (wgid % nig) / gsz; return true;
+        u.pm = fm + ((wgid % nig) % gsz); u.pn = (wgid % nig) / gsz; u.k0 = 0; u.nt = ntk; return true;
     }
     __device__ __forceinline__ void a_ready(const Unit&) const {}
     __device__ __forceinline__ void done(const Unit&) const {}
@@ -75,9 +75,21 @@
         }
     }
 };
+struct TailSplitOrder {
+    StaticOrder full; int G, c, KS, ntp;
+    __host__ __device__ void init(int G_, int c_, int K_, int KS_) { full.init(16384, 1024, G_, c_, K_); G = G_; c = c_; KS = KS_; ntp = K_ / BK / KS_; }
+    __host__ __device__ bool next(int i, Unit& u) const {
+        const long L = (long)i * G + c;
+        if (L < 256) { StaticOrder f = full; f.G = 1; f.c = (int)L; return f.next(0, u); }
+        const int s = (int)(L - 256); if (s >= 16 * KS) return false;
+        const int tu = s / KS, part = s % KS; u.pm = 64 + (tu >> 2); u.pn = tu & 3; u.k0 = part * ntp * BK; u.nt = ntp; return true;
+    }
+    __device__ __forceinline__ void a_ready(const Unit&) const {}
+    __device__ __forceinline__ void done(const Unit&) const {}
+};
 struct EpiRes {
     static constexpr bool PERM = false, AFTER_DRAIN = false;
-    const float* base_p; const float* base_s; float* out; const float* gate;
+    const float* base_p; const float* base_s; float* out; const float* gate; float* parts;
     __device__ __forceinline__ void operator()(const f32x4 (&acc)[2][2][4][2], const Unit& u, int wr, int wc, int fr, int fq) const {
         const int row0 = u.pm * BM + wr * 64 + fr, col0 = u.pn * BM + wc * 32 + 4 * fq;
 #pragma unroll
@@ -92,8 +104,8 @@
                 for (int bj = 0; bj < 2; ++bj)
 #pragma unroll
                     for (int n = 0; n < 2; ++n) { const int c = col0 + bj * HALF + n * 16;
-                        const f32x4 bv = *(const f32x4*)(brow + c), gv = *(const f32x4*)(g + c);
-                        *(f32x4*)(orow + c) = bv + gv * acc[ai][bj][m][n]; }
+                        if (u.pm >= 64) *(f32x4*)(parts + (size_t)(u.k0 / (u.nt * BK)) * 1048576 + (size_t)(row - NTOKP) * DM + c) = acc[ai][bj][m][n];
+                        else { const f32x4 bv = *(const f32x4*)(brow + c), gv = *(const f32x4*)(g + c); *(f32x4*)(orow + c) = bv + gv * acc[ai][bj][m][n]; } }
             }
     }
 };
@@ -121,7 +133,7 @@
 template <class Epi, class Sched, bool ALIGN_EPI = false, bool SP2 = false>
 __device__ __forceinline__ void gemm_phase(PG8_LAS unsigned char* lds, const Gemm g, const Sched& S, const Epi& E) {
     const int tid = threadIdx.x, wid = __builtin_amdgcn_readfirstlane(tid >> 6), lane = tid & 63, wr = wid >> 2, wc = wid & 3, fr = lane & 15, fq = lane >> 4;
-    const int K = g.K, nt = K / BK;
+    const int K = g.K;
     unsigned voffA[2], voffB[2];
 #pragma unroll
     for (int i = 0; i < 2; ++i) { int R, C; stage_rc(tid * 16 + i * 8192, R, C); const int Rb = Epi::PERM ? ((R & ~31) + perm32(R & 31)) : R;
@@ -155,7 +167,7 @@
 #pragma unroll
                 for (int n = 0; n < 2; ++n) acc[a][b][m][n] = (f32x4){0.f, 0.f, 0.f, 0.f};
     bf16x8 At[4][2], B0[2][2], B1[2][2];
-    const char* cA = (const char*)g.A + (size_t)cur.pm * tstep; const char* cB = (const char*)g.Bt + (size_t)cur.pn * tstep;
+    const char* cA = (const char*)g.A + (size_t)cur.pm * tstep + (size_t)cur.k0 * 2; const char* cB = (const char*)g.Bt + (size_t)cur.pn * tstep + (size_t)cur.k0 * 2; int nt = cur.nt;
     S.a_ready(cur);
     if constexpr (SP2) {
         PG8_STAGE(PG8_SB(0, 0), cB, voffB); PG8_STAGE(PG8_SB(0, 1), cB + hstep, voffB); PG8_STAGE(PG8_SA(0, 0), cA, voffA); PG8_STAGE(PG8_SA(0, 1), cA + hstep, voffA);
@@ -172,7 +184,7 @@
     }
     for (;;) {
         const bool has_next = S.next(ui + 1, nxt);
-        const char* nA = has_next ? (const char*)g.A + (size_t)nxt.pm * tstep : cA; const char* nB = has_next ? (const char*)g.Bt + (size_t)nxt.pn * tstep : cB;
+        const char* nA = has_next ? (const char*)g.A + (size_t)nxt.pm * tstep + (size_t)nxt.k0 * 2 : cA; const char* nB = has_next ? (const char*)g.Bt + (size_t)nxt.pn * tstep + (size_t)nxt.k0 * 2 : cB;
         for (int t = 0; t < nt; t += 2) {
             const bool last = (t == nt - 2);
             const char* a1 = cA + (size_t)(t + 1) * kstep;
@@ -218,7 +230,7 @@
                 for (int m = 0; m < 4; ++m)
 #pragma unroll
                     for (int n = 0; n < 2; ++n) acc[a][b][m][n] = (f32x4){0.f, 0.f, 0.f, 0.f};
-        cur = nxt; cA = nA; cB = nB; ++ui;
+        cur = nxt; cA = nA; cB = nB; nt = cur.nt; ++ui;
         if constexpr (ALIGN_EPI) { if (wr == 1) PG8_BAR; }
     }
     PG8_WAIT_V(0);
@@ -250,6 +262,9 @@
 constexpr size_t WS_H = 34 * MiB, WS_MIX = 68 * MiB, WS_PROJ = 102 * MiB, WS_END = 230 * MiB;
 constexpr size_t WS_SRET = WS_H, WS_SGLA = WS_H + 16 * MiB, WS_HID = WS_PROJ;
 constexpr int ROPE_ROWS = 2056;
+constexpr size_t WS_PART1 = WS_PROJ + 94 * MiB;
+constexpr size_t WS_PART2 = WS_H;
+constexpr size_t WS_BL = 31 * MiB + 256 * 1024;
 constexpr int C_QR = 0, C_KR = 512, C_VR = 1024, C_GR = 1536, C_QG = 2048, C_KG = 2304, C_VG = 2560, C_GG = 3072, C_LR = 3584;
 constexpr size_t O_Y = 0, O_SRP = (size_t)NTOK * DM, O_SGP = O_SRP + 8 * 4 * 128 * 128, O_SRS = O_SGP + 8 * 4 * 64 * 128, O_SGS = O_SRS + (size_t)128 * 4 * 128 * 128;
 
@@ -284,7 +299,7 @@
 struct Frame {
     const float *x_p, *x_s, *st_ret, *st_gla, *c_p, *c_s, *w_ada, *b_ada, *mix_norm, *w_in, *w_gk, *b_gk, *ret_norm, *gla_norm, *w_out, *ffn_norm, *w_gu, *w_dn, *fin_norm;
     float* out; unsigned char* ws;
-    bf16 *WIN, *WOUT, *WGU, *WDN, *H, *MIX, *PROJ, *HID, *SRET, *SGLA; float *MOD, *RC, *RS;
+    bf16 *WIN, *WOUT, *WGU, *WDN, *H, *MIX, *PROJ, *HID, *SRET, *SGLA; float *MOD, *RC, *RS, *UR, *UG, *BL;
 };
 
 __device__ __forceinline__ void p0_transpose_item(const float* W, int ldw, bf16* WT, int K, int kind, int item, LAS float* scr) {
@@ -360,16 +375,28 @@
         else p0_transpose_item(F.w_dn, DM, F.WDN, DFF, 2, it - N_IN - N_OUT - N_GU, scr);
     }
 }
-template <bool MODULATE> __device__ __forceinline__ void norm_phase(const float* xp, const float* xs, const float* gain, const float* mod, int shi, int sci, bf16* H, float* Y) {
+template <bool MODULATE> __device__ __forceinline__ void norm_phase(const float* xp, const float* xs, const float* gain, const float* mod, int shi, int sci, bf16* H, float* Y,
+                                                                    const float* parts, int nparts, const float* gate) {
     const int lane = threadIdx.x & 63, gw = blockIdx.x * 8 + (threadIdx.x >> 6), nw = gridDim.x * 8;
     f32x4 g[4];
 #pragma unroll
     for (int i = 0; i < 4; ++i) g[i] = *(const f32x4*)(gain + 4 * lane + 256 * i);
     for (int row = gw; row < NTOK; row += nw) {
         const float* x = row < NTOKP ? xp + (size_t)row * DM : xs + (size_t)(row - NTOKP) * DM;
-        f32x4 v[4]; float ss = 0.f;
-#pragma unroll
-        for (int i = 0; i < 4; ++i) { v[i] = *(const f32x4*)(x + 4 * lane + 256 * i); ss += v[i][0] * v[i][0] + v[i][1] * v[i][1] + v[i][2] * v[i][2] + v[i][3] * v[i][3]; }
+        f32x4 v[4];
+#pragma unroll
+        for (int i = 0; i < 4; ++i) v[i] = *(const f32x4*)(x + 4 * lane + 256 * i);
+        if (nparts > 0 && row >= NTOKP) {
+            const float* gp = gate + (size_t)row_seq(row) * MODW; const float* pp = parts + (size_t)(row - NTOKP) * DM;
+#pragma unroll
+            for (int i = 0; i < 4; ++i) { const int c = 4 * lane + 256 * i; f32x4 s = (f32x4){0.f, 0.f, 0.f, 0.f};
+                for (int p = 0; p < nparts; ++p) s += *(const f32x4*)(pp + (size_t)p * 1048576 + c);
+                v[i] += *(const f32x4*)(gp + c) * s;
+                if (MODULATE) *(f32x4*)(Y + (size_t)row * DM + c) = v[i]; }
+        }
+        float ss = 0.f;
+#pragma unroll
+        for (int i = 0; i < 4; ++i) ss += v[i][0] * v[i][0] + v[i][1] * v[i][1] + v[i][2] * v[i][2] + v[i][3] * v[i][3];
         ss = wave_sum(ss);
         const float rstd = rsqrtf(ss * (1.0f / DM) + 1e-6f);
         if (MODULATE) {
@@ -385,43 +412,39 @@
         }
     }
 }
-__device__ __forceinline__ void ret_pass1(const Frame& F, int item, LAS unsigned char* lds) {
-    const int b = item >> 4, h = (item >> 2) & 3, s = item & 3;
+typedef short s16x4 __attribute__((ext_vector_type(4)));
+__device__ __forceinline__ bf16x8 frag_tr(const LAS bf16* base, int krow0, int col0, int ls, int lane) {
+    const int l15 = lane & 15, quad = lane >> 4;
+    const LAS bf16* a = base + (krow0 + quad * 8 + (l15 >> 2)) * ls + col0 + 4 * (l15 & 3);
+    const s16x4 lo = __builtin_bit_cast(s16x4, __builtin_amdgcn_ds_read_tr16_b64_v4i16((LAS s16x4*)a));
+    const s16x4 hi = __builtin_bit_cast(s16x4, __builtin_amdgcn_ds_read_tr16_b64_v4i16((LAS s16x4*)(a + 4 * ls)));
+    return (bf16x8){lo[0], lo[1], lo[2], lo[3], hi[0], hi[1], hi[2], hi[3]};
+}
+__device__ __forceinline__ void ret_u_item(const Frame& F, int item, LAS unsigned char* lds) {
+    const int b = item >> 6, h = (item >> 4) & 3, n = item & 15;
     const int t = threadIdx.x, lane = t & 63, w = __builtin_amdgcn_readfirstlane(t >> 6), l15 = lane & 15, quad = lane >> 4;
-    LAS bf16* Kt = (LAS bf16*)lds;
-    LAS bf16* Vt = Kt + 128 * 136;
+    LAS bf16* Ks = (LAS bf16*)lds; LAS bf16* Vs = Ks + 128 * 136;
+    const size_t row0 = (size_t)b * 2048 + n * 128;
     const float lg2 = log1pf(-exp2f(-5.0f - (float)h)) * 1.4426950408889634f;
-    const float gC = exp2f(lg2 * 128.0f);
-    f32x4 acc[2]; acc[0] = (f32x4){0.f, 0.f, 0.f, 0.f}; acc[1] = acc[0];
-    for (int n = 0; n < 16; ++n) {
-        const bf16* kg = F.PROJ + (size_t)(b * 2048 + n * 128) * NPROJ + C_KR + h * 128;
-        const bf16* vg = F.PROJ + (size_t)(b * 2048 + n * 128) * NPROJ + C_VR + h * 128 + s * 32;
-        for (int idx = t; idx < 1024; idx += NTHR) { const int d8 = idx >> 6, jp = idx & 63;
-            const v4u a = *(const v4u*)(kg + (size_t)(2 * jp) * NPROJ + d8 * 8), bb = *(const v4u*)(kg + (size_t)(2 * jp + 1) * NPROJ + d8 * 8);
-            const float da = __builtin_amdgcn_exp2f(lg2 * (float)(127 - 2 * jp)), db = __builtin_amdgcn_exp2f(lg2 * (float)(126 - 2 * jp));
-#pragma unroll
-            for (int e = 0; e < 4; ++e) {
-                *(LAS unsigned*)(Kt + (d8 * 8 + 2 * e) * 136 + 2 * jp) = pk2(bf2f(a[e] & 0xffffu) * da, bf2f(bb[e] & 0xffffu) * db);
-                *(LAS unsigned*)(Kt + (d8 * 8 + 2 * e + 1) * 136 + 2 * jp) = pk2(bf2f(a[e] >> 16) * da, bf2f(bb[e] >> 16) * db);
-            } }
-        tile_g2l_T<128, 4>(vg, NPROJ, Vt, 136);
-        { bf16* sp = F.SRET + (size_t)((b * 4 + h) * 16 + n) * 16384;
-#pragma unroll
-          for (int vt = 0; vt < 2; ++vt)
-#pragma unroll
-              for (int r = 0; r < 4; ++r) sp[(s * 32 + 16 * vt + quad * 4 + r) * 128 + 16 * w + l15] = f2bf(acc[vt][r]); }
-        __syncthreads();
-#pragma unroll
-        for (int vt = 0; vt < 2; ++vt) { acc[vt] = acc[vt] * gC;
-#pragma unroll
-            for (int ks = 0; ks < 4; ++ks) acc[vt] = MFMA16(frag(Vt, 16 * vt + l15, ks * 32 + quad * 8, 136), frag(Kt, 16 * w + l15, ks * 32 + quad * 8, 136), acc[vt]); }
-        __syncthreads();
-    }
-    float* so = F.out + O_SRP + (size_t)(b * 4 + h) * 16384;
-#pragma unroll
-    for (int vt = 0; vt < 2; ++vt)
-#pragma unroll
-        for (int r = 0; r < 4; ++r) so[(16 * w + l15) * 128 + s * 32 + 16 * vt + quad * 4 + r] = acc[vt][r];
+    tile_g2l<128, 16>(F.PROJ + row0 * NPROJ + C_KR + h * 128, NPROJ, Ks, 136);
+    for (int idx = t; idx < 128 * 16; idx += NTHR) { const int j = idx >> 4, c = idx & 15;
+        const v4u v = *(const v4u*)(F.PROJ + (row0 + j) * NPROJ + C_VR + h * 128 + c * 8); const float dec = __builtin_amdgcn_exp2f(lg2 * (float)(127 - j));
+        v4u o;
+#pragma unroll
+        for (int e = 0; e < 4; ++e) o[e] = pk2(bf2f(v[e] & 0xffffu) * dec, bf2f(v[e] >> 16) * dec);
+        *(LAS v4u*)(Vs + j * 136 + c * 8) = o; }
+    __syncthreads();
+    bf16x8 av[4];
+#pragma unroll
+    for (int ks = 0; ks < 4; ++ks) av[ks] = frag_tr(Vs, ks * 32, 16 * w, 136, lane);
+    float* U = F.UR + (size_t)item * 16384;
+#pragma unroll
+    for (int dt = 0; dt < 8; ++dt) { f32x4 acc = (f32x4){0.f, 0.f, 0.f, 0.f};
+#pragma unroll
+        for (int ks = 0; ks < 4; ++ks) acc = MFMA16(av[ks], frag_tr(Ks, ks * 32, 16 * dt, 136, lane), acc);
+#pragma unroll
+        for (int r = 0; r < 4; ++r) U[(16 * w + quad * 4 + r) * 128 + 16 * dt + l15] = acc[r]; }
+    __syncthreads();
 }
 __device__ __forceinline__ void gla_gk_cumsum(const Frame& F, int h, size_t row0, LAS float* bcum, LAS float* lrs, LAS float* tot) {
     const int t = threadIdx.x, dcol = t & 63, jg = t >> 6;
@@ -448,51 +471,76 @@
     for (int i = 0; i < 8; ++i) bcum[(jg * 8 + i) * 64 + dcol] = pre + gl[i];
     __syncthreads();
 }
-__device__ __forceinline__ void gla_pass1(const Frame& F, int item, LAS unsigned char* lds) {
-    const int b = item >> 4, h = (item >> 2) & 3, s = item & 3;
+__device__ __forceinline__ void gla_u_item(const Frame& F, int item, LAS unsigned char* lds) {
+    const int b = item >> 7, h = (item >> 5) & 3, n = item & 31;
     const int t = threadIdx.x, lane = t & 63, w = __builtin_amdgcn_readfirstlane(t >> 6), l15 = lane & 15, quad = lane >> 4;
-    LAS bf16* Kt = (LAS bf16*)lds;
-    LAS bf16* Vt = Kt + 64 * 72;
-    LAS float* bcum = (LAS float*)(lds + 16384);
+    LAS bf16* Ks = (LAS bf16*)lds;
+    LAS bf16* Vs = Ks + 64 * 72;
+    LAS float* bcum = (LAS float*)(lds + 32768);
     LAS float* lrs = bcum + 4096;
     LAS float* tot = lrs + 1024;
-    const int vt = w >> 2, dt = w & 3;
-    f32x4 acc = (f32x4){0.f, 0.f, 0.f, 0.f};
-    for (int n = 0; n < 32; ++n) {
-        const size_t row0 = (size_t)b * 2048 + n * 64;
-        gla_gk_cumsum(F, h, row0, bcum, lrs, tot);
-        if (t < 256) { const int d8 = t >> 5, jp = t & 31;
-            const bf16* kg = F.PROJ + row0 * NPROJ + C_KG + h * 64 + d8 * 8;
-            const v4u a = *(const v4u*)(kg + (size_t)(2 * jp) * NPROJ), bb = *(const v4u*)(kg + (size_t)(2 * jp + 1) * NPROJ);
-#pragma unroll
-            for (int e = 0; e < 4; ++e) {
-                const int d0 = d8 * 8 + 2 * e;
-                const float bl0 = bcum[63 * 64 + d0], bl1 = bcum[63 * 64 + d0 + 1];
-                const float ea0 = __expf(bl0 - bcum[(2 * jp) * 64 + d0]), eb0 = __expf(bl0 - bcum[(2 * jp + 1) * 64 + d0]);
-                const float ea1 = __expf(bl1 - bcum[(2 * jp) * 64 + d0 + 1]), eb1 = __expf(bl1 - bcum[(2 * jp + 1) * 64 + d0 + 1]);
-                *(LAS unsigned*)(Kt + d0 * 72 + 2 * jp) = pk2(bf2f(a[e] & 0xffffu) * ea0, bf2f(bb[e] & 0xffffu) * eb0);
-                *(LAS unsigned*)(Kt + (d0 + 1) * 72 + 2 * jp) = pk2(bf2f(a[e] >> 16) * ea1, bf2f(bb[e] >> 16) * eb1);
-            } }
-        else if (t < 384) { const int u = t - 256, v8 = u >> 5, jp = u & 31;
-            const bf16* vg = F.PROJ + row0 * NPROJ + C_VG + h * 128 + s * 32 + v8 * 8;
-            const v4u a = *(const v4u*)(vg + (size_t)(2 * jp) * NPROJ), bb = *(const v4u*)(vg + (size_t)(2 * jp + 1) * NPROJ);
-#pragma unroll
-            for (int e = 0; e < 4; ++e) {
-                *(LAS unsigned*)(Vt + (v8 * 8 + 2 * e) * 72 + 2 * jp) = (a[e] & 0xffffu) | (bb[e] << 16);
-                *(LAS unsigned*)(Vt + (v8 * 8 + 2 * e + 1) * 72 + 2 * jp) = (a[e] >> 16) | (bb[e] & 0xffff0000u);
-            } }
-        { bf16* sp = F.SGLA + (size_t)((b * 4 + h) * 32 + n) * 8192;
-#pragma unroll
-          for (int r = 0; r < 4; ++r) sp[(s * 32 + 16 * vt + quad * 4 + r) * 64 + 16 * dt + l15] = f2bf(acc[r]); }
-        __syncthreads();
-        acc = acc * __expf(bcum[63 * 64 + 16 * dt + l15]);
-#pragma unroll
-        for (int ks = 0; ks < 2; ++ks) acc = MFMA16(frag(Vt, 16 * vt + l15, ks * 32 + quad * 8, 72), frag(Kt, 16 * dt + l15, ks * 32 + quad * 8, 72), acc);
-    }
-    float* so = F.out + O_SGP + (size_t)(b * 4 + h) * 8192;
-#pragma unroll
-    for (int r = 0; r < 4; ++r) so[(16 * dt + l15) * 128 + s * 32 + 16 * vt + quad * 4 + r] = acc[r];
-    __syncthreads();
+    const size_t row0 = (size_t)b * 2048 + n * 64;
+    tile_g2l<64, 16>(F.PROJ + row0 * NPROJ + C_VG + h * 128, NPROJ, Vs, 136);
+    const int i = t >> 3, d8 = (t & 7) * 8;
+    const v4u k = *(const v4u*)(F.PROJ + (row0 + i) * NPROJ + C_KG + h * 64 + d8);
+    gla_gk_cumsum(F, h, row0, bcum, lrs, tot);
+    { const f32x4 b0 = *(const LAS f32x4*)(bcum + i * 64 + d8), b1 = *(const LAS f32x4*)(bcum + i * 64 + d8 + 4);
+      const f32x4 l0 = *(const LAS f32x4*)(bcum + 63 * 64 + d8), l1 = *(const LAS f32x4*)(bcum + 63 * 64 + d8 + 4);
+      const f32x4 e0 = l0 - b0, e1 = l1 - b1; v4u ko;
+      ko.x = pk2(bf2f(k.x & 0xffffu) * __expf(e0[0]), bf2f(k.x >> 16) * __expf(e0[1])); ko.y = pk2(bf2f(k.y & 0xffffu) * __expf(e0[2]), bf2f(k.y >> 16) * __expf(e0[3]));
+      ko.z = pk2(bf2f(k.z & 0xffffu) * __expf(e1[0]), bf2f(k.z >> 16) * __expf(e1[1])); ko.w = pk2(bf2f(k.w & 0xffffu) * __expf(e1[2]), bf2f(k.w >> 16) * __expf(e1[3]));
+      *(LAS v4u*)(Ks + i * 72 + d8) = ko; }
+    if (t < 64) F.BL[(size_t)item * 64 + t] = bcum[63 * 64 + t];
+    __syncthreads();
+    bf16x8 av[2];
+#pragma unroll
+    for (int ks = 0; ks < 2; ++ks) av[ks] = frag_tr(Vs, ks * 32, 16 * w, 136, lane);
+    float* U = F.UG + (size_t)item * 8192;
+#pragma unroll
+    for (int dt = 0; dt < 4; ++dt) { f32x4 acc = (f32x4){0.f, 0.f, 0.f, 0.f};
+#pragma unroll
+        for (int ks = 0; ks < 2; ++ks) acc = MFMA16(av[ks], frag_tr(Ks, ks * 32, 16 * dt, 72, lane), acc);
+#pragma unroll
+        for (int r = 0; r < 4; ++r) U[(16 * w + quad * 4 + r) * 64 + 16 * dt + l15] = acc[r]; }
+    __syncthreads();
+}
+__device__ __forceinline__ void scan_phase(const Frame& F) {
+    for (int gt = blockIdx.x * NTHR + threadIdx.x; gt < 98304; gt += gridDim.x * NTHR) {
+        float S[8];
+#pragma unroll
+        for (int e = 0; e < 8; ++e) S[e] = 0.f;
+        if (gt < 65536) {
+            const int bh = gt >> 11, e2 = gt & 2047, v = e2 >> 4, d8 = (e2 & 15) * 8;
+            const float gC = exp2f(log1pf(-exp2f(-5.0f - (float)(bh & 3))) * 1.4426950408889634f * 128.0f);
+            const float* U = F.UR + (size_t)bh * 16 * 16384 + v * 128 + d8; bf16* Sp = F.SRET + (size_t)bh * 16 * 16384 + v * 128 + d8;
+            for (int n0 = 0; n0 < 16; n0 += 4) { f32x4 u[4][2];
+#pragma unroll
+                for (int k = 0; k < 4; ++k) { u[k][0] = *(const f32x4*)(U + (size_t)(n0 + k) * 16384); u[k][1] = *(const f32x4*)(U + (size_t)(n0 + k) * 16384 + 4); }
+#pragma unroll
+                for (int k = 0; k < 4; ++k) { v4u o; o.x = pk2(S[0], S[1]); o.y = pk2(S[2], S[3]); o.z = pk2(S[4], S[5]); o.w = pk2(S[6], S[7]);
+                    *(v4u*)(Sp + (size_t)(n0 + k) * 16384) = o;
+#pragma unroll
+                    for (int e = 0; e < 8; ++e) S[e] = gC * S[e] + u[k][e >> 2][e & 3]; } }
+            float* so = F.out + O_SRP + (size_t)bh * 16384;
+#pragma unroll
+            for (int e = 0; e < 8; ++e) so[(d8 + e) * 128 + v] = S[e];
+        } else {
+            const int g2 = gt - 65536, bh = g2 >> 10, e2 = g2 & 1023, v = e2 >> 3, d8 = (e2 & 7) * 8;
+            const float* U = F.UG + (size_t)bh * 32 * 8192 + v * 64 + d8; bf16* Sp = F.SGLA + (size_t)bh * 32 * 8192 + v * 64 + d8; const float* BLp = F.BL + (size_t)bh * 32 * 64 + d8;
+            for (int n0 = 0; n0 < 32; n0 += 4) { f32x4 u[4][2], bl[4][2];
+#pragma unroll
+                for (int k = 0; k < 4; ++k) { u[k][0] = *(const f32x4*)(U + (size_t)(n0 + k) * 8192); u[k][1] = *(const f32x4*)(U + (size_t)(n0 + k) * 8192 + 4);
+                    bl[k][0] = *(const f32x4*)(BLp + (n0 + k) * 64); bl[k][1] = *(const f32x4*)(BLp + (n0 + k) * 64 + 4); }
+#pragma unroll
+                for (int k = 0; k < 4; ++k) { v4u o; o.x = pk2(S[0], S[1]); o.y = pk2(S[2], S[3]); o.z = pk2(S[4], S[5]); o.w = pk2(S[6], S[7]);
+                    *(v4u*)(Sp + (size_t)(n0 + k) * 8192) = o;
+#pragma unroll
+                    for (int e = 0; e < 8; ++e) S[e] = __expf(bl[k][e >> 2][e & 3]) * S[e] + u[k][e >> 2][e & 3]; } }
+            float* so = F.out + O_SGP + (size_t)bh * 8192;
+#pragma unroll
+            for (int e = 0; e < 8; ++e) so[(d8 + e) * 128 + v] = S[e];
+        }
+    }
 }
 template <int DK, bool GLA> __device__ __forceinline__ void sample_item(const Frame& F, int bs, int h, LAS unsigned char* lds) {
     const int t = threadIdx.x, lane = t & 63, w = t >> 6;
@@ -502,6 +550,13 @@
     LAS float* vs = dc + 8 * DK;
     LAS float* part = vs + 8 * 128;
     LAS float* lrs = part + 4 * 8 * 128;
+    constexpr int DPT = DK / 4;
+    const int v = t & 127, dq = t >> 7, d0 = dq * DPT;
+    const float* S0 = (GLA ? F.st_gla : F.st_ret) + (size_t)(bs * 4 + h) * DK * 128;
+    float* So = F.out + (GLA ? O_SGS : O_SRS) + (size_t)(bs * 4 + h) * DK * 128;
+    float S[DPT];
+#pragma unroll
+    for (int i = 0; i < DPT; ++i) S[i] = __builtin_nontemporal_load(S0 + (d0 + i) * 128 + v);
     const size_t row0 = (size_t)NTOKP + bs * 8;
     const int qcol = GLA ? C_QG + h * 64 : C_QR + h * 128, kcol = GLA ? C_KG + h * 64 : C_KR + h * 128;
     const int vcol = GLA ? C_VG + h * 128 : C_VR + h * 128, gcol = GLA ? C_GG + h * 128 : C_GR + h * 128;
@@ -515,13 +570,6 @@
         for (int r = 0; r < 16; ++r) z += lrs[tok * 16 + r] * F.w_gk[r * 256 + h * 64 + d];
         dc[t] = __expf(logsig16(z));
         __syncthreads(); }
-    constexpr int DPT = DK / 4;
-    const int v = t & 127, dq = t >> 7, d0 = dq * DPT;
-    const float* S0 = (GLA ? F.st_gla : F.st_ret) + (size_t)(bs * 4 + h) * DK * 128;
-    float* So = F.out + (GLA ? O_SGS : O_SRS) + (size_t)(bs * 4 + h) * DK * 128;
-    float S[DPT];
-#pragma unroll
-    for (int i = 0; i < DPT; ++i) S[i] = S0[(d0 + i) * 128 + v];
     const float gam = 1.0f - exp2f(-5.0f - (float)h);
 #pragma unroll
     for (int tok = 0; tok < 8; ++tok) { const float vv = vs[tok * 128 + v]; float po = 0.f;
@@ -533,7 +581,7 @@
             for (int e = 0; e < 4; ++e) { S[i4 + e] = dd[e] * S[i4 + e] + kk[e] * vv; po += qq[e] * S[i4 + e]; } }
         part[(dq * 8 + tok) * 128 + v] = po; }
 #pragma unroll
-    for (int i = 0; i < DPT; ++i) So[(d0 + i) * 128 + v] = S[i];
+    for (int i = 0; i < DPT; ++i) __builtin_nontemporal_store(S[i], So + (d0 + i) * 128 + v);
     __syncthreads();
     { const int tok = w; const size_t row = row0 + tok; const float* gain = (GLA ? F.gla_norm : F.ret_norm) + h * 128;
       float o[2];
@@ -554,7 +602,7 @@
     tile_g2l<128, 16>(F.PROJ + row0 * NPROJ + C_QR + h * 128, NPROJ, Qs, 136);
     tile_g2l<128, 16>(F.PROJ + row0 * NPROJ + C_KR + h * 128, NPROJ, Ks, 136);
     tile_g2l<128, 16>(F.SRET + (size_t)((b * 4 + h) * 16 + n) * 16384, 128, St, 136);
-    tile_g2l_T<128, 16>(F.PROJ + row0 * NPROJ + C_VR + h * 128, NPROJ, Vt, 136);
+    tile_g2l<128, 16>(F.PROJ + row0 * NPROJ + C_VR + h * 128, NPROJ, Vt, 136);
     __syncthreads();
     const float lg2 = log1pf(-exp2f(-5.0f - (float)h)) * 1.4426950408889634f;
     const int i0 = 16 * w;
@@ -588,7 +636,7 @@
     const int nks = (w >> 1) + 1;
     for (int ks = 0; ks < nks; ++ks) { const bf16x8 aa = frag(At, l15, ks * 32 + quad * 8, 136);
 #pragma unroll
-        for (int vt = 0; vt < 8; ++vt) acc[vt] = MFMA16(aa, frag(Vt, 16 * vt + l15, ks * 32 + quad * 8, 136), acc[vt]); }
+        for (int vt = 0; vt < 8; ++vt) acc[vt] = MFMA16(aa, frag_tr(Vt, ks * 32, 16 * vt, 136, lane), acc[vt]); }
     f32x4 ss = (f32x4){0.f, 0.f, 0.f, 0.f};
 #pragma unroll
     for (int vt = 0; vt < 8; ++vt) ss += acc[vt] * acc[vt];
@@ -607,14 +655,14 @@
     LAS bf16* Qs = (LAS bf16*)lds;
     LAS bf16* Ks = Qs + 64 * 72;
     LAS bf16* Vt = Ks + 64 * 72;
-    LAS bf16* St = Vt + 128 * 72;
+    LAS bf16* St = Vt + 64 * 136;
     LAS bf16* Aw = St + 128 * 72;
     LAS float* bcum = (LAS float*)(lds + 73728);
     LAS float* lrs = bcum + 4096;
     LAS float* tot = lrs + 1024;
     LAS float* ssx = tot + 512;
     const size_t row0 = (size_t)b * 2048 + n * 64;
-    tile_g2l_T<64, 16>(F.PROJ + row0 * NPROJ + C_VG + h * 128, NPROJ, Vt, 72);
+    tile_g2l<64, 16>(F.PROJ + row0 * NPROJ + C_VG + h * 128, NPROJ, Vt, 136);
     tile_g2l<128, 8>(F.SGLA + (size_t)((b * 4 + h) * 32 + n) * 8192, 64, St, 72);
     gla_gk_cumsum(F, h, row0, bcum, lrs, tot);
     { const int i = t >> 3, d8 = (t & 7) * 8;
@@ -652,7 +700,7 @@
     const int nks = (rt >> 1) + 1;
     for (int ks = 0; ks < nks; ++ks) { const bf16x8 aa = frag(At, l15, ks * 32 + quad * 8, 72);
 #pragma unroll
-        for (int v4 = 0; v4 < 4; ++v4) acc[v4] = MFMA16(aa, frag(Vt, 16 * (vh * 4 + v4) + l15, ks * 32 + quad * 8, 72), acc[v4]); }
+        for (int v4 = 0; v4 < 4; ++v4) acc[v4] = MFMA16(aa, frag_tr(Vt, ks * 32, 16 * (vh * 4 + v4), 136, lane), acc[v4]); }
     f32x4 ss = (f32x4){0.f, 0.f, 0.f, 0.f};
 #pragma unroll
     for (int v4 = 0; v4 < 4; ++v4) ss += acc[v4] * acc[v4];
@@ -739,7 +787,7 @@
 #ifndef MK_N_LAUNCHES
 #define MK_N_LAUNCHES 1
 #endif
-constexpr int N_PHASES = 10;
+constexpr int N_PHASES = 11;
 #ifndef PROBE_PH
 #define PROBE_PH (-1)
 #define PROBE_REPS 1
@@ -761,31 +809,33 @@
     F.WIN = (bf16*)(a.ws + WS_WIN); F.WOUT = (bf16*)(a.ws + WS_WOUT); F.WGU = (bf16*)(a.ws + WS_WGU); F.WDN = (bf16*)(a.ws + WS_WDN);
     F.H = (bf16*)(a.ws + WS_H); F.MIX = (bf16*)(a.ws + WS_MIX); F.PROJ = (bf16*)(a.ws + WS_PROJ); F.HID = (bf16*)(a.ws + WS_HID);
     F.SRET = (bf16*)(a.ws + WS_SRET); F.SGLA = (bf16*)(a.ws + WS_SGLA);
+    F.UR = a.out; F.UG = a.out + (size_t)512 * 16384; F.BL = (float*)(a.ws + WS_BL);
     F.MOD = (float*)(a.ws + WS_MOD); F.RC = (float*)(a.ws + WS_ROPE); F.RS = F.RC + ROPE_ROWS * 64;
     const int G = gridDim.x, bx = blockIdx.x, lo = a.ph_lo, hi = a.ph_hi;
 #define IN(k) (lo <= (k) && (k) < hi)
 #define SEAM(k) do { if (IN(k) && IN((k) + 1)) xcd_barrier(bar); } while (0)
 #define RUN(k, BODY) do { if (IN(k)) { for (int rep = 0; rep < ((PROBE_PH == (k)) ? PROBE_REPS : 1); ++rep) { if (rep) xcd_barrier(bar); BODY; } } SEAM(k); } while (0)
 #define PH0 p0_prologue(F, lds)
-#define PH1 norm_phase<true>(F.x_p, F.x_s, F.mix_norm, F.MOD, 0, 1, F.H, nullptr)
-#define PH2 { pg8::Gemm g{F.H, F.WIN, NTOK, NPROJ, DM}; pg8::StaticOrder S; S.init(NTOK, NPROJ, G, bx); pg8::EpiProj E{F.PROJ, F.RC, F.RS}; \
+#define PH1 norm_phase<true>(F.x_p, F.x_s, F.mix_norm, F.MOD, 0, 1, F.H, nullptr, nullptr, 0, nullptr)
+#define PH2 { pg8::Gemm g{F.H, F.WIN, NTOK, NPROJ, DM}; pg8::StaticOrder S; S.init(NTOK, NPROJ, G, bx, DM); pg8::EpiProj E{F.PROJ, F.RC, F.RS}; \
         pg8::gemm_phase<pg8::EpiProj, pg8::StaticOrder, true, true>(lds, g, S, E); }
-#define PH3 { for (int it = bx; it < 256; it += G) { if (it < 128) ret_pass1(F, it, lds); else gla_pass1(F, it - 128, lds); } \
+#define PH3 { for (int it = bx; it < 1536; it += G) { if (it < 512) ret_u_item(F, it, lds); else gla_u_item(F, it - 512, lds); } \
         for (int j = bx; j < 1024; j += G) { if (j < 512) sample_item<128, false>(F, j >> 2, j & 3, lds); else sample_item<64, true>(F, (j - 512) >> 2, j & 3, lds); } }
+#define PHSCAN scan_phase(F)
 #define PH4 { for (int it = bx; it < 1536; it += G) { if (it < 512) ret_pass2(F, it, lds); else gla_pass2(F, it - 512, lds); } }
-#define PH5 { pg8::Gemm g{F.MIX, F.WOUT, NTOK, DM, DM}; pg8::StaticOrder S; S.init(NTOK, DM, G, bx); pg8::EpiRes E{F.x_p, F.x_s, F.out, F.MOD + 2 * DM}; \
-        pg8::gemm_phase<pg8::EpiRes, pg8::StaticOrder, true, true>(lds, g, S, E); }
-#define PH6 norm_phase<true>(F.out, F.out + (size_t)NTOKP * DM, F.ffn_norm, F.MOD, 3, 4, F.H, nullptr)
-#define PH7 { pg8::Gemm g{F.H, F.WGU, NTOK, 2 * DFF, DM}; pg8::StaticOrder S; S.init(NTOK, 2 * DFF, G, bx); pg8::EpiSwiGLU E{F.HID}; \
+#define PH5 { pg8::Gemm g{F.MIX, F.WOUT, NTOK, DM, DM}; pg8::TailSplitOrder S; S.init(G, bx, DM, 8); pg8::EpiRes E{F.x_p, F.x_s, F.out, F.MOD + 2 * DM, (float*)(a.ws + WS_PART1)}; \
+        pg8::gemm_phase<pg8::EpiRes, pg8::TailSplitOrder, true, true>(lds, g, S, E); }
+#define PH6 norm_phase<true>(F.out, F.x_s, F.ffn_norm, F.MOD, 3, 4, F.H, F.out, (const float*)(a.ws + WS_PART1), 8, F.MOD + 2 * DM)
+#define PH7 { pg8::Gemm g{F.H, F.WGU, NTOK, 2 * DFF, DM}; pg8::StaticOrder S; S.init(NTOK, 2 * DFF, G, bx, DM); pg8::EpiSwiGLU E{F.HID}; \
         pg8::gemm_phase<pg8::EpiSwiGLU, pg8::StaticOrder, true, true>(lds, g, S, E); }
-#define PH8 { pg8::Gemm g{F.HID, F.WDN, NTOK, DM, DFF}; pg8::StaticOrder S; S.init(NTOK, DM, G, bx); pg8::EpiRes E{F.out, F.out + (size_t)NTOKP * DM, F.out, F.MOD + 5 * DM}; \
-        pg8::gemm_phase<pg8::EpiRes, pg8::StaticOrder, true, true>(lds, g, S, E); }
-#define PH9 norm_phase<false>(F.out, F.out + (size_t)NTOKP * DM, F.fin_norm, nullptr, 0, 0, nullptr, F.out)
+#define PH8 { pg8::Gemm g{F.HID, F.WDN, NTOK, DM, DFF}; pg8::TailSplitOrder S; S.init(G, bx, DFF, 11); pg8::EpiRes E{F.out, F.out + (size_t)NTOKP * DM, F.out, F.MOD + 5 * DM, (float*)(a.ws + WS_PART2)}; \
+        pg8::gemm_phase<pg8::EpiRes, pg8::TailSplitOrder, true, true>(lds, g, S, E); }
+#define PH9 norm_phase<false>(F.out, F.out + (size_t)NTOKP * DM, F.fin_norm, nullptr, 0, 0, nullptr, F.out, (const float*)(a.ws + WS_PART2), 11, F.MOD + 5 * DM)
     RUN(0, PH0); RUN(1, PH1);
 #ifdef PROBE_SYNCS
     for (int i = 0; i < PROBE_SYNCS; ++i) xcd_barrier(bar);
 #endif
-    RUN(2, PH2); RUN(3, PH3); RUN(4, PH4); RUN(5, PH5); RUN(6, PH6); RUN(7, PH7); RUN(8, PH8); RUN(9, PH9);
+    RUN(2, PH2); RUN(3, PH3); RUN(4, PHSCAN); RUN(5, PH4); RUN(6, PH5); RUN(7, PH6); RUN(8, PH7); RUN(9, PH8); RUN(10, PH9);
 }
 
 extern "C" void kernel_launch(void* const* d_in, const int* in_sizes, int n_in, void* d_out, int out_size, void* d_ws, size_t ws_size, hipStream_t stream) {
```

After: 820.8 us. 11.0% less time.
